# Kernel tuning notes

Hardware: AMD Instinct MI355X
Metric: run time of the kernel (lower is better)

## Reference

```python
"""Two-layer hybrid autoregressive decoder trunk (interleaved + parallel head groups).

Layer 0 (even): x += 1/2 SwiGLU(RMSNorm(x));
                x += W_out [ S5 diagonal SSM + GLU | multi-head latent attention ] (one combined W_in);
                x += 1/2 SwiGLU(RMSNorm(x)).
Layer 1 (odd):  x += 1/2 SwiGLU(RMSNorm(x));
                x += differential attention (partial rotary) on RMSNorm(x);
                x += 1/2 SwiGLU(RMSNorm(x)).
Final RMSNorm.

Inputs: x (BATCH, SEQ, D_MODEL) float32, positions (BATCH, SEQ) int32, weights.
Output: (BATCH, SEQ, D_MODEL).
"""
import math
import jax, jax.numpy as jnp
from jax import lax

D_MODEL = 1024
BATCH = 2
SEQ = 8192
DEPTH = 2

N_EVEN = (DEPTH + 1) // 2
N_ODD = DEPTH // 2
NORM_EPS = 1e-6
Q_BLOCK = 128
D_FF = 2816
S5_WIDTH = D_MODEL // 2
S5_GROUP_CH = 16
S5_GROUPS = S5_WIDTH // S5_GROUP_CH
S5_STATE = 64
S5_DT_MIN = 1e-3
S5_DT_MAX = 1e-1
MLA_HEADS = 8
MLA_NOPE = 64
MLA_ROPE = 32
MLA_V = 64
MLA_Q_LORA = 384
MLA_KV_LORA = 256
MLA_ROPE_THETA = 10000.0
EVEN_IN = S5_WIDTH + MLA_Q_LORA + MLA_KV_LORA + MLA_ROPE
EVEN_MIX = S5_WIDTH + MLA_HEADS * MLA_V
DIFF_HEADS = 8
DIFF_HEAD_DIM = D_MODEL // DIFF_HEADS // 2
DIFF_ROT = DIFF_HEAD_DIM // 4
ROPE_THETA = 500000.0
ODD_IN = 3 * DIFF_HEADS * 2 * DIFF_HEAD_DIM
ODD_MIX = DIFF_HEADS * 2 * DIFF_HEAD_DIM


F32 = jnp.float32


def _rmsnorm(x, g):
    xf = x.astype(F32)
    y = xf * lax.rsqrt(jnp.mean(xf * xf, axis=-1, keepdims=True) + NORM_EPS)
    return (y * g.astype(F32)).astype(x.dtype)


def _swiglu(h, w_gu, w_down):
    g, u = jnp.split(h @ w_gu, 2, axis=-1)
    return (jax.nn.silu(g) * u) @ w_down


def _rope_tables(positions, rot_dim, theta):
    half = rot_dim // 2
    inv = theta ** (-jnp.arange(half, dtype=F32) * 2.0 / rot_dim)
    ang = positions.astype(F32)[..., None] * inv
    return jnp.cos(ang), jnp.sin(ang)


def _apply_rope(x, cos, sin):
    half = cos.shape[-1]
    shape = (cos.shape[0],) + (1,) * (x.ndim - 3) + cos.shape[1:]
    c = cos.reshape(shape)
    s = sin.reshape(shape)
    xf = x.astype(F32)
    x1 = xf[..., :half]
    x2 = xf[..., half:2 * half]
    out = jnp.concatenate([x1 * c - x2 * s, x2 * c + x1 * s, xf[..., 2 * half:]], axis=-1)
    return out.astype(x.dtype)


def _causal_mask(i, s):
    qpos = i * Q_BLOCK + jnp.arange(Q_BLOCK)
    return jnp.arange(s)[None, :] <= qpos[:, None]


def _causal_attention(q, k, v):
    bsz, nh, s, dk = q.shape
    dv = v.shape[-1]
    nb = s // Q_BLOCK
    scale = dk ** -0.5
    qb = q.reshape(bsz, nh, nb, Q_BLOCK, dk).transpose(2, 0, 1, 3, 4)

    def block(args):
        qi, i = args
        sc = jnp.einsum('bhqd,bhkd->bhqk', qi, k).astype(F32) * scale
        sc = jnp.where(_causal_mask(i, s), sc, -jnp.inf)
        p = jax.nn.softmax(sc, axis=-1)
        return jnp.einsum('bhqk,bhkd->bhqd', p.astype(v.dtype), v)

    o = lax.map(block, (qb, jnp.arange(nb)))
    return o.transpose(1, 2, 0, 3, 4).reshape(bsz, nh, s, dv)


def _diff_attention(q, k, v, lam):
    bsz, nh, _, s, d = q.shape
    dv = v.shape[-1]
    nb = s // Q_BLOCK
    scale = d ** -0.5
    qb = q.reshape(bsz, nh, 2, nb, Q_BLOCK, d).transpose(3, 0, 1, 2, 4, 5)

    def block(args):
        qi, i = args
        sc = jnp.einsum('bhmqd,bhmkd->bhmqk', qi, k).astype(F32) * scale
        sc = jnp.where(_causal_mask(i, s), sc, -jnp.inf)
        p = jax.nn.softmax(sc, axis=-1)
        w = p[:, :, 0] - lam * p[:, :, 1]
        return jnp.einsum('bhqk,bhkd->bhqd', w.astype(v.dtype), v)

    o = lax.map(block, (qb, jnp.arange(nb)))
    return o.transpose(1, 2, 0, 3, 4).reshape(bsz, nh, s, dv)


def _s5(u, lam_re, lam_im, log_dt, b_re, b_im, c_re, c_im, d_skip, w_glu, b_glu):
    bsz, s, _ = u.shape
    uf = u.astype(F32).reshape(bsz, s, S5_GROUPS, S5_GROUP_CH)
    dt = jnp.exp(log_dt.astype(F32))[:, None]
    lr = lam_re.astype(F32)
    li = lam_im.astype(F32)
    mag = jnp.exp(lr * dt)
    ang = li * dt
    ab_re = mag * jnp.cos(ang)
    ab_im = mag * jnp.sin(ang)
    den = lr * lr + li * li
    nr = ab_re - 1.0
    f_re = (nr * lr + ab_im * li) / den
    f_im = (ab_im * lr - nr * li) / den
    br = b_re.astype(F32)
    bi = b_im.astype(F32)
    bb_re = f_re[..., None] * br - f_im[..., None] * bi
    bb_im = f_re[..., None] * bi + f_im[..., None] * br
    bu_re = jnp.einsum('bsgh,gph->sbgp', uf, bb_re)
    bu_im = jnp.einsum('bsgh,gph->sbgp', uf, bb_im)
    a_re = jnp.broadcast_to(ab_re[None, None], (s, 1, S5_GROUPS, S5_STATE))
    a_im = jnp.broadcast_to(ab_im[None, None], (s, 1, S5_GROUPS, S5_STATE))

    def combine(e_i, e_j):
        ar_i, ai_i, xr_i, xi_i = e_i
        ar_j, ai_j, xr_j, xi_j = e_j
        return (ar_j * ar_i - ai_j * ai_i,
                ar_j * ai_i + ai_j * ar_i,
                ar_j * xr_i - ai_j * xi_i + xr_j,
                ar_j * xi_i + ai_j * xr_i + xi_j)

    _, _, x_re, x_im = lax.associative_scan(combine, (a_re, a_im, bu_re, bu_im), axis=0)
    y = (jnp.einsum('sbgp,ghp->bsgh', x_re, c_re.astype(F32))
         - jnp.einsum('sbgp,ghp->bsgh', x_im, c_im.astype(F32))
         + d_skip.astype(F32) * uf)
    g = jax.nn.gelu(y.reshape(bsz, s, S5_WIDTH))
    out = g * jax.nn.sigmoid(g @ w_glu.astype(F32) + b_glu.astype(F32))
    return out.astype(u.dtype)


def _even_mixer(h, cos_m, sin_m, w_in, lam_re, lam_im, log_dt, b_re, b_im, c_re, c_im,
                d_skip, w_glu, b_glu, q_norm, w_uq, kv_norm, w_ukv, w_out):
    bsz, s, _ = h.shape
    proj = h @ w_in
    u, c_q, c_kv, k_rope = jnp.split(
        proj, [S5_WIDTH, S5_WIDTH + MLA_Q_LORA, S5_WIDTH + MLA_Q_LORA + MLA_KV_LORA], axis=-1)
    s5_out = _s5(u, lam_re, lam_im, log_dt, b_re, b_im, c_re, c_im, d_skip, w_glu, b_glu)
    q = (_rmsnorm(c_q, q_norm) @ w_uq).reshape(bsz, s, MLA_HEADS, MLA_NOPE + MLA_ROPE).transpose(0, 2, 1, 3)
    kv = (_rmsnorm(c_kv, kv_norm) @ w_ukv).reshape(bsz, s, MLA_HEADS, MLA_NOPE + MLA_V).transpose(0, 2, 1, 3)
    k_nope, v = kv[..., :MLA_NOPE], kv[..., MLA_NOPE:]
    q_pe = _apply_rope(q[..., MLA_NOPE:], cos_m, sin_m)
    k_pe = _apply_rope(k_rope, cos_m, sin_m)[:, None]
    q_full = jnp.concatenate([q[..., :MLA_NOPE], q_pe], axis=-1)
    k_full = jnp.concatenate([k_nope, jnp.broadcast_to(k_pe, (bsz, MLA_HEADS, s, MLA_ROPE))], axis=-1)
    o = _causal_attention(q_full, k_full, v)
    o = o.transpose(0, 2, 1, 3).reshape(bsz, s, MLA_HEADS * MLA_V)
    return jnp.concatenate([s5_out, o], axis=-1) @ w_out


def _odd_mixer(h, cos_t, sin_t, layer_idx, w_in, lq1, lk1, lq2, lk2, subln, w_out):
    bsz, s, _ = h.shape
    q, k, v = jnp.split(h @ w_in, 3, axis=-1)
    q = q.reshape(bsz, s, DIFF_HEADS, 2, DIFF_HEAD_DIM).transpose(0, 2, 3, 1, 4)
    k = k.reshape(bsz, s, DIFF_HEADS, 2, DIFF_HEAD_DIM).transpose(0, 2, 3, 1, 4)
    v = v.reshape(bsz, s, DIFF_HEADS, 2 * DIFF_HEAD_DIM).transpose(0, 2, 1, 3)
    q = _apply_rope(q, cos_t, sin_t)
    k = _apply_rope(k, cos_t, sin_t)
    lam_init = 0.8 - 0.6 * math.exp(-0.3 * layer_idx)
    lam = (jnp.exp(jnp.sum(lq1.astype(F32) * lk1.astype(F32)))
           - jnp.exp(jnp.sum(lq2.astype(F32) * lk2.astype(F32))) + lam_init)
    o = _diff_attention(q, k, v, lam)
    o = _rmsnorm(o, subln) * (1.0 - lam_init)
    o = o.transpose(0, 2, 1, 3).reshape(bsz, s, ODD_MIX)
    return o @ w_out


def setup_inputs(seed: int = 0) -> dict:
    key = jax.random.key(seed)
    ks = iter(jax.random.split(key, 32))

    def nrm(shape, scale):
        return jax.random.normal(next(ks), shape, F32) * scale

    def gain(shape):
        return 1.0 + nrm(shape, 0.02)

    G, P, H = S5_GROUPS, S5_STATE, S5_GROUP_CH
    x = nrm((BATCH, SEQ, D_MODEL), 1.0)
    positions = jnp.broadcast_to(jnp.arange(SEQ, dtype=jnp.int32)[None, :], (BATCH, SEQ))
    ffn_norm = gain((DEPTH, 2, D_MODEL))
    ffn_w_gu = nrm((DEPTH, 2, D_MODEL, 2 * D_FF), D_MODEL ** -0.5)
    ffn_w_down = nrm((DEPTH, 2, D_FF, D_MODEL), D_FF ** -0.5)
    ev_norm = gain((N_EVEN, D_MODEL))
    ev_w_in = nrm((N_EVEN, D_MODEL, EVEN_IN), D_MODEL ** -0.5)
    s5_lambda_re = -0.5 + nrm((N_EVEN, G, P), 0.01)
    s5_lambda_im = jnp.pi * jnp.arange(P, dtype=F32)[None, None, :] + nrm((N_EVEN, G, P), 0.01)
    s5_log_dt = jax.random.uniform(next(ks), (N_EVEN, G), F32,
                                   minval=math.log(S5_DT_MIN), maxval=math.log(S5_DT_MAX))
    s5_b_re = nrm((N_EVEN, G, P, H), (2 * H) ** -0.5)
    s5_b_im = nrm((N_EVEN, G, P, H), (2 * H) ** -0.5)
    s5_c_re = nrm((N_EVEN, G, H, P), P ** -0.5)
    s5_c_im = nrm((N_EVEN, G, H, P), P ** -0.5)
    s5_d = nrm((N_EVEN, G, H), 1.0)
    s5_w_glu = nrm((N_EVEN, S5_WIDTH, S5_WIDTH), S5_WIDTH ** -0.5)
    s5_b_glu = nrm((N_EVEN, S5_WIDTH), 0.01)
    mla_q_norm = gain((N_EVEN, MLA_Q_LORA))
    mla_w_uq = nrm((N_EVEN, MLA_Q_LORA, MLA_HEADS * (MLA_NOPE + MLA_ROPE)), MLA_Q_LORA ** -0.5)
    mla_kv_norm = gain((N_EVEN, MLA_KV_LORA))
    mla_w_ukv = nrm((N_EVEN, MLA_KV_LORA, MLA_HEADS * (MLA_NOPE + MLA_V)), MLA_KV_LORA ** -0.5)
    ev_w_out = nrm((N_EVEN, EVEN_MIX, D_MODEL), EVEN_MIX ** -0.5)
    od_norm = gain((N_ODD, D_MODEL))
    od_w_in = nrm((N_ODD, D_MODEL, ODD_IN), D_MODEL ** -0.5)
    diff_lq1 = nrm((N_ODD, DIFF_HEAD_DIM), 0.1)
    diff_lk1 = nrm((N_ODD, DIFF_HEAD_DIM), 0.1)
    diff_lq2 = nrm((N_ODD, DIFF_HEAD_DIM), 0.1)
    diff_lk2 = nrm((N_ODD, DIFF_HEAD_DIM), 0.1)
    diff_subln = gain((N_ODD, 2 * DIFF_HEAD_DIM))
    od_w_out = nrm((N_ODD, ODD_MIX, D_MODEL), ODD_MIX ** -0.5)
    final_norm = gain((D_MODEL,))
    return {"x": x, "positions": positions, "ffn_norm": ffn_norm, "ffn_w_gu": ffn_w_gu,
            "ffn_w_down": ffn_w_down, "ev_norm": ev_norm, "ev_w_in": ev_w_in,
            "s5_lambda_re": s5_lambda_re, "s5_lambda_im": s5_lambda_im, "s5_log_dt": s5_log_dt,
            "s5_b_re": s5_b_re, "s5_b_im": s5_b_im, "s5_c_re": s5_c_re, "s5_c_im": s5_c_im,
            "s5_d": s5_d, "s5_w_glu": s5_w_glu, "s5_b_glu": s5_b_glu, "mla_q_norm": mla_q_norm,
            "mla_w_uq": mla_w_uq, "mla_kv_norm": mla_kv_norm, "mla_w_ukv": mla_w_ukv,
            "ev_w_out": ev_w_out, "od_norm": od_norm, "od_w_in": od_w_in, "diff_lq1": diff_lq1,
            "diff_lk1": diff_lk1, "diff_lq2": diff_lq2, "diff_lk2": diff_lk2,
            "diff_subln": diff_subln, "od_w_out": od_w_out, "final_norm": final_norm}


def reference(x, positions, ffn_norm, ffn_w_gu, ffn_w_down, ev_norm, ev_w_in, s5_lambda_re,
              s5_lambda_im, s5_log_dt, s5_b_re, s5_b_im, s5_c_re, s5_c_im, s5_d, s5_w_glu,
              s5_b_glu, mla_q_norm, mla_w_uq, mla_kv_norm, mla_w_ukv, ev_w_out, od_norm, od_w_in,
              diff_lq1, diff_lk1, diff_lq2, diff_lk2, diff_subln, od_w_out, final_norm):
    cos_t, sin_t = _rope_tables(positions, DIFF_ROT, ROPE_THETA)
    cos_m, sin_m = _rope_tables(positions, MLA_ROPE, MLA_ROPE_THETA)
    for l in range(DEPTH):
        x = x + 0.5 * _swiglu(_rmsnorm(x, ffn_norm[l, 0]), ffn_w_gu[l, 0], ffn_w_down[l, 0])
        i = l // 2
        if l % 2 == 0:
            h = _rmsnorm(x, ev_norm[i])
            x = x + _even_mixer(h, cos_m, sin_m, ev_w_in[i], s5_lambda_re[i], s5_lambda_im[i],
                                s5_log_dt[i], s5_b_re[i], s5_b_im[i], s5_c_re[i], s5_c_im[i],
                                s5_d[i], s5_w_glu[i], s5_b_glu[i], mla_q_norm[i], mla_w_uq[i],
                                mla_kv_norm[i], mla_w_ukv[i], ev_w_out[i])
        else:
            h = _rmsnorm(x, od_norm[i])
            x = x + _odd_mixer(h, cos_t, sin_t, l, od_w_in[i], diff_lq1[i], diff_lk1[i],
                               diff_lq2[i], diff_lk2[i], diff_subln[i], od_w_out[i])
        x = x + 0.5 * _swiglu(_rmsnorm(x, ffn_norm[l, 1]), ffn_w_gu[l, 1], ffn_w_down[l, 1])
    return _rmsnorm(x, final_norm)
```

## Files before the change

kernel.hip:

```cpp
#include <hip/hip_runtime.h>
#include <hip/hip_cooperative_groups.h>
#include <cstdio>
#include <cstdint>
namespace cg = cooperative_groups;
__device__ __forceinline__ int opaque_tid() { int t = threadIdx.x; asm volatile("" : "+v"(t)); return t; }
namespace pg8 {
#define PG8_LAS __attribute__((address_space(3)))
typedef unsigned short bf16_t;
typedef short bf16x8 __attribute__((ext_vector_type(8)));
typedef float f32x4 __attribute__((ext_vector_type(4)));
typedef unsigned u32x4 __attribute__((ext_vector_type(4)));
constexpr int BM = 256, BK = 64, HALF = 128, HTB = HALF * BK * 2  , STAGE_BYTES = 8 * HTB, NXCD = 8, WGM = 8;

__host__ __device__ __forceinline__ int lds_byte(int r, int c) { const int st = (r >> 4) * 2 + (c >> 5), rr = r & 15, cc = c & 31, ob = rr * 64 + cc * 2; return st * 1024 + (ob ^ (((ob >> 9) & 1) << 5)); }
__host__ __device__ __forceinline__ void stage_rc(int b, int& R, int& C) { const int st = b / 1024, sb = b % 1024, swz = sb ^ (((sb >> 9) & 1) << 5); R = (st >> 1) * 16 + swz / 64; C = (st & 1) * 32 + (swz % 64) / 2; }
__host__ __device__ __forceinline__ int perm32(int rho) { const int n = rho >> 4, i = rho & 15; return 8 * (i >> 2) + 4 * n + (i & 3); }

struct Unit { int pm, pn; };
struct Gemm { const bf16_t* A; const bf16_t* Bt; int M, N, K, lda, ldb; };

struct StaticOrder {
    int nM, nN, nwg, G, c;
    __host__ __device__ void init(int M, int N, int G_, int c_) { nM = M / BM; nN = N / BM; nwg = nM * nN; G = G_; c = c_; }
    __host__ __device__ bool next(int i, Unit& u) const {
        const long L = (long)i * G + c; if (L >= nwg) return false;
        int wgid = (int)L; { const int q = nwg / NXCD, r = nwg % NXCD, xcd = wgid % NXCD, off = wgid / NXCD; wgid = (xcd < r ? xcd * (q + 1) : r * (q + 1) + (xcd - r) * q) + off; }
        const int nig = WGM * nN, gid = wgid / nig, fm = gid * WGM, gsz = (nM - fm) < WGM ? (nM - fm) : WGM;
        u.pm = fm + ((wgid % nig) % gsz); u.pn = (wgid % nig) / gsz; return true;
    }
    __device__ __forceinline__ void a_ready(const Unit&) const {}
    __device__ __forceinline__ void done(const Unit&) const {}
};
template <class Epi, class Sched, bool ALIGN_EPI = false, bool SP2 = false>
__device__ __forceinline__ void gemm_phase(PG8_LAS unsigned char* lds, const Gemm g, const Sched& S, const Epi& E) {
    const int tid = opaque_tid(), wid = __builtin_amdgcn_readfirstlane(tid >> 6), lane = tid & 63, wr = wid >> 2, wc = wid & 3, fr = lane & 15, fq = lane >> 4;
    int nt_ = g.K / BK; asm volatile("" : "+s"(nt_)); const int nt = nt_;
    unsigned voffA[2], voffB[2];
#pragma unroll
    for (int i = 0; i < 2; ++i) { int R, C; stage_rc(tid * 16 + i * 8192, R, C); const int Rb = Epi::PERM ? ((R & ~31) + perm32(R & 31)) : R;
        voffA[i] = (unsigned)(R * g.lda + C) * 2u; voffB[i] = (unsigned)(Rb * g.ldb + C) * 2u; }
    const size_t kstep = (size_t)(BK * 2);
    const size_t hstepA = (size_t)HALF * g.lda * 2, hstepB = (size_t)HALF * g.ldb * 2;
    const size_t tstepA = 2 * hstepA, tstepB = 2 * hstepB;
    const unsigned ldsw = (unsigned)wid * 1024u;
    const int aoff = lds_byte(wr * 64 + fr, fq * 8), boff = lds_byte(wc * 32 + fr, fq * 8);
#define PG8_SA(b, h) (((b) * 2 + (h)) * HTB)
#define PG8_SB(b, h) ((4 + (b) * 2 + (h)) * HTB)
#define PG8_STAGE(bufoff, gbase, voff) do { _Pragma("unroll") for (int _i = 0; _i < 2; ++_i) \
        __builtin_amdgcn_global_load_lds((const unsigned*)((const char*)(gbase) + (voff)[_i]), (PG8_LAS unsigned*)(lds + (bufoff) + ldsw + _i * 8192), 16, 0, 0); } while (0)
#define PG8_LDA(dst, b, h) do { _Pragma("unroll") for (int m = 0; m < 4; ++m) _Pragma("unroll") for (int k = 0; k < 2; ++k) dst[m][k] = *(const PG8_LAS bf16x8*)(lds + PG8_SA(b, h) + aoff + m * 2048 + k * 1024); } while (0)
#define PG8_LDB(dst, b, h) do { _Pragma("unroll") for (int n = 0; n < 2; ++n) _Pragma("unroll") for (int k = 0; k < 2; ++k) dst[n][k] = *(const PG8_LAS bf16x8*)(lds + PG8_SB(b, h) + boff + n * 2048 + k * 1024); } while (0)
#define PG8_MMA(ai, bj, At, Bt) do { __builtin_amdgcn_s_setprio(1); _Pragma("unroll") for (int m = 0; m < 4; ++m) _Pragma("unroll") for (int n = 0; n < 2; ++n) _Pragma("unroll") for (int k = 0; k < 2; ++k) \
        acc[ai][bj][m][n] = __builtin_amdgcn_mfma_f32_16x16x32_bf16(Bt[n][k], At[m][k], acc[ai][bj][m][n], 0, 0, 0); __builtin_amdgcn_s_setprio(0); } while (0)
#define PG8_WAIT_V(n) asm volatile("s_waitcnt vmcnt(" #n ")" ::: "memory")
#define PG8_WAIT_L(n) asm volatile("s_waitcnt lgkmcnt(" #n ")" ::: "memory")
#define PG8_BAR __builtin_amdgcn_s_barrier()
#define PG8_SCHED __builtin_amdgcn_sched_barrier(0)
    Unit cur, nxt; int ui = 0;
    if (!S.next(0, cur)) return;
    f32x4 acc[2][2][4][2];
#pragma unroll
    for (int a = 0; a < 2; ++a)
#pragma unroll
        for (int b = 0; b < 2; ++b)
#pragma unroll
            for (int m = 0; m < 4; ++m)
#pragma unroll
                for (int n = 0; n < 2; ++n) acc[a][b][m][n] = (f32x4){0.f, 0.f, 0.f, 0.f};
    bf16x8 At[4][2], B0[2][2], B1[2][2];
    const char* cA = (const char*)g.A + (size_t)cur.pm * tstepA; const char* cB = (const char*)g.Bt + (size_t)cur.pn * tstepB;
    S.a_ready(cur);
    if constexpr (SP2) {
        PG8_STAGE(PG8_SB(0, 0), cB, voffB); PG8_STAGE(PG8_SB(0, 1), cB + hstepB, voffB); PG8_STAGE(PG8_SA(0, 0), cA, voffA); PG8_STAGE(PG8_SA(0, 1), cA + hstepA, voffA);
        if (wr == 1) PG8_BAR;
        PG8_WAIT_V(2); PG8_BAR;
        PG8_STAGE(PG8_SB(1, 0), cB + kstep, voffB); PG8_STAGE(PG8_SA(1, 0), cA + kstep, voffA); PG8_STAGE(PG8_SB(1, 1), cB + hstepB + kstep, voffB);
        PG8_WAIT_V(6); PG8_BAR;
    } else {
        PG8_STAGE(PG8_SB(0, 0), cB, voffB); PG8_STAGE(PG8_SA(0, 0), cA, voffA); PG8_STAGE(PG8_SB(0, 1), cB + hstepB, voffB); PG8_STAGE(PG8_SA(0, 1), cA + hstepA, voffA);
        if (wr == 1) PG8_BAR;
        PG8_WAIT_V(4); PG8_BAR;
        PG8_STAGE(PG8_SB(1, 0), cB + kstep, voffB); PG8_STAGE(PG8_SA(1, 0), cA + kstep, voffA); PG8_STAGE(PG8_SB(1, 1), cB + hstepB + kstep, voffB);
        PG8_WAIT_V(6); PG8_BAR;
    }
    for (;;) {
        const bool has_next = S.next(ui + 1, nxt);
        const char* nA = has_next ? (const char*)g.A + (size_t)nxt.pm * tstepA : cA; const char* nB = has_next ? (const char*)g.Bt + (size_t)nxt.pn * tstepB : cB;
        for (int t = 0; t < nt; t += 2) {
            const bool last = (t == nt - 2);
            const char* a1 = cA + (size_t)(t + 1) * kstep;
            const char* a2 = last ? nA : cA + (size_t)(t + 2) * kstep; const char* b2 = last ? nB : cB + (size_t)(t + 2) * kstep;
            const char* a3 = a2 + kstep; const char* b3 = b2 + kstep;
            if (last && has_next) S.a_ready(nxt);
            if constexpr (SP2) {
            PG8_LDB(B0, 0, 0); PG8_LDB(B1, 0, 1); PG8_SCHED; PG8_LDA(At, 0, 0); PG8_STAGE(PG8_SA(1, 1), a1 + hstepA, voffA);
            PG8_WAIT_V(8); PG8_WAIT_L(0); PG8_BAR; PG8_MMA(0, 0, At, B0); PG8_MMA(0, 1, At, B1); PG8_BAR; PG8_SCHED;
            PG8_LDA(At, 0, 1); PG8_STAGE(PG8_SB(0, 0), b2, voffB); PG8_STAGE(PG8_SB(0, 1), b2 + hstepB, voffB); PG8_STAGE(PG8_SA(0, 0), a2, voffA);
            PG8_WAIT_V(8); PG8_WAIT_L(0); PG8_BAR; PG8_MMA(1, 0, At, B0); PG8_MMA(1, 1, At, B1); PG8_BAR; PG8_SCHED;
            PG8_LDB(B0, 1, 0); PG8_LDB(B1, 1, 1); PG8_SCHED; PG8_LDA(At, 1, 0); PG8_STAGE(PG8_SA(0, 1), a2 + hstepA, voffA);
            PG8_WAIT_V(8); PG8_WAIT_L(0); PG8_BAR; PG8_MMA(0, 0, At, B0); PG8_MMA(0, 1, At, B1); PG8_BAR; PG8_SCHED;
            PG8_LDA(At, 1, 1); PG8_STAGE(PG8_SB(1, 0), b3, voffB); PG8_STAGE(PG8_SB(1, 1), b3 + hstepB, voffB); PG8_STAGE(PG8_SA(1, 0), a3, voffA);
            PG8_WAIT_V(8); PG8_WAIT_L(0); PG8_BAR; PG8_MMA(1, 0, At, B0); PG8_MMA(1, 1, At, B1); PG8_BAR; PG8_SCHED;
            } else {
            PG8_LDB(B0, 0, 0); PG8_SCHED; PG8_LDA(At, 0, 0); PG8_STAGE(PG8_SA(1, 1), a1 + hstepA, voffA);
            PG8_WAIT_L(8); PG8_BAR; PG8_WAIT_L(0); PG8_MMA(0, 0, At, B0); PG8_BAR; PG8_SCHED;
            PG8_LDB(B1, 0, 1); PG8_STAGE(PG8_SB(0, 0), b2, voffB);
            PG8_BAR; PG8_WAIT_L(0); PG8_MMA(0, 1, At, B1); PG8_BAR;
            PG8_LDA(At, 0, 1); PG8_STAGE(PG8_SA(0, 0), a2, voffA);
            PG8_BAR; PG8_WAIT_L(0); PG8_MMA(1, 0, At, B0); PG8_BAR; PG8_SCHED;
            PG8_STAGE(PG8_SB(0, 1), b2 + hstepB, voffB);
            PG8_WAIT_V(6); PG8_BAR; PG8_MMA(1, 1, At, B1); PG8_BAR;
            PG8_LDB(B0, 1, 0); PG8_SCHED; PG8_LDA(At, 1, 0); PG8_STAGE(PG8_SA(0, 1), a2 + hstepA, voffA);
            PG8_WAIT_L(8); PG8_BAR; PG8_WAIT_L(0); PG8_MMA(0, 0, At, B0); PG8_BAR; PG8_SCHED;
            PG8_LDB(B1, 1, 1); PG8_STAGE(PG8_SB(1, 0), b3, voffB);
            PG8_BAR; PG8_WAIT_L(0); PG8_MMA(0, 1, At, B1); PG8_BAR;
            PG8_LDA(At, 1, 1); PG8_STAGE(PG8_SA(1, 0), a3, voffA);
            PG8_BAR; PG8_WAIT_L(0); PG8_MMA(1, 0, At, B0); PG8_BAR; PG8_SCHED;
            PG8_STAGE(PG8_SB(1, 1), b3 + hstepB, voffB);
            PG8_WAIT_V(6); PG8_BAR; PG8_MMA(1, 1, At, B1); PG8_BAR;
            }
        }
        if constexpr (ALIGN_EPI) { if (wr == 0) PG8_BAR; }
        if constexpr (!Epi::AFTER_DRAIN) { E(acc, cur, wr, wc, fr, fq); S.done(cur); }
        if (!has_next) break;
#pragma unroll
        for (int a = 0; a < 2; ++a)
#pragma unroll
            for (int b = 0; b < 2; ++b)
#pragma unroll
                for (int m = 0; m < 4; ++m)
#pragma unroll
                    for (int n = 0; n < 2; ++n) acc[a][b][m][n] = (f32x4){0.f, 0.f, 0.f, 0.f};
        cur = nxt; cA = nA; cB = nB; ++ui;
        if constexpr (ALIGN_EPI) { if (wr == 1) PG8_BAR; }
    }
    PG8_WAIT_V(0);
    if constexpr (!ALIGN_EPI) { if (wr == 0) PG8_BAR; }
    PG8_BAR;
    if constexpr (Epi::AFTER_DRAIN) { E.fused(acc, cur, wr, wc, fr, fq, lds, wid, lane); S.done(cur); }
#undef PG8_SA
#undef PG8_SB
#undef PG8_STAGE
#undef PG8_LDA
#undef PG8_LDB
#undef PG8_MMA
#undef PG8_WAIT_V
#undef PG8_WAIT_L
#undef PG8_BAR
#undef PG8_SCHED
}
}
#define LAS __attribute__((address_space(3)))
typedef unsigned short bf16_t;
typedef short bf16x8 __attribute__((ext_vector_type(8)));
typedef float f32x4 __attribute__((ext_vector_type(4)));
typedef float f32x2 __attribute__((ext_vector_type(2)));
typedef float f32x16 __attribute__((ext_vector_type(16)));
typedef unsigned u32x4 __attribute__((ext_vector_type(4)));
typedef unsigned u32x2 __attribute__((ext_vector_type(2)));
typedef __bf16 bf16x2_t __attribute__((ext_vector_type(2)));
using pg8::Unit;

constexpr int T_ = 16384, S_ = 8192, D_ = 1024, FF_ = 2816;
constexpr float EPS = 1e-6f, LOG2E = 1.4426950408889634f;
constexpr float QSCALE1 = 0.10206207261596575f * LOG2E;
constexpr float QSCALE2 = 0.125f * LOG2E;
constexpr float LAM_INIT = 0.35550906759096934f;
constexpr size_t MiB = 1u << 20;
constexpr size_t WS_SS = 0, WS_S5P = 1 * MiB, WS_ROPE = 2 * MiB;
constexpr size_t WS_WGU = 6 * MiB, WS_WD = 50 * MiB, WS_WEVIN = 72 * MiB, WS_WUQ = 75 * MiB, WS_WUKV = 76 * MiB, WS_WGLU = 77 * MiB, WS_WEVOUT = 78 * MiB, WS_WODIN = 80 * MiB, WS_WODOUT = 86 * MiB;
constexpr size_t WS_XB = 88 * MiB, WS_OV = 120 * MiB;
constexpr size_t WS_ACT = WS_OV;
constexpr size_t WS_U = WS_OV, WS_CQ = WS_OV + 32 * MiB, WS_CKV = WS_OV + 44 * MiB, WS_KPE = WS_OV + 52 * MiB, WS_Q1 = WS_OV + 53 * MiB, WS_K1 = WS_OV + 77 * MiB, WS_VT1 = WS_OV + 101 * MiB,
                 WS_ST = WS_OV + 117 * MiB, WS_G = WS_OV + 121 * MiB, WS_MIX = WS_OV + 137 * MiB;
constexpr size_t WS_Q2 = WS_OV, WS_K2 = WS_OV + 32 * MiB, WS_VT2 = WS_OV + 64 * MiB, WS_OA = WS_OV + 96 * MiB, WS_O1S = WS_OV + 128 * MiB;
constexpr size_t WS_END = 289 * MiB;
constexpr int LDS_BYTES = 135168;

__constant__ float INV_M[16] = {1.000000000e+00f, 5.623413252e-01f, 3.162277660e-01f, 1.778279410e-01f, 1.000000000e-01f, 5.623413252e-02f, 3.162277660e-02f, 1.778279410e-02f,
                                1.000000000e-02f, 5.623413252e-03f, 3.162277660e-03f, 1.778279410e-03f, 1.000000000e-03f, 5.623413252e-04f, 3.162277660e-04f, 1.778279410e-04f};
__constant__ float INV_T[8] = {1.000000000e+00f, 1.939227447e-01f, 3.760603093e-02f, 7.292664737e-03f, 1.414213562e-03f, 2.742481757e-04f, 5.318295897e-05f, 1.031338538e-05f};

__device__ __forceinline__ unsigned pk2(float lo, float hi) { f32x2 v = {lo, hi}; bf16x2_t b = __builtin_convertvector(v, bf16x2_t); return __builtin_bit_cast(unsigned, b); }
__device__ __forceinline__ float bf2f(unsigned h) { return __builtin_bit_cast(float, h << 16); }
__device__ __forceinline__ float wave_sum(float v) {
#pragma unroll
    for (int o = 1; o < 64; o <<= 1) v += __shfl_xor(v, o);
    return v;
}
__device__ __forceinline__ void wave_lds_sync() { asm volatile("s_waitcnt lgkmcnt(0)" ::: "memory"); __builtin_amdgcn_wave_barrier(); }
__device__ __forceinline__ float sigmoidf_(float v) { return __builtin_amdgcn_rcpf(1.f + __builtin_amdgcn_exp2f(-v * LOG2E)); }
typedef __attribute__((address_space(1))) void* gvoidp;
__device__ __forceinline__ gvoidp ldptr(const LAS unsigned long long* tab, int i) { const unsigned long long v = tab[i]; const unsigned lo = __builtin_amdgcn_readfirstlane((unsigned)v), hi = __builtin_amdgcn_readfirstlane((unsigned)(v >> 32)); return (gvoidp)(((unsigned long long)hi << 32) | lo); }
__device__ __forceinline__ int swap23(int s) { return (s & ~12) | ((s & 4) << 1) | ((s & 8) >> 1); }

struct EpiSwiglu { static constexpr bool PERM = true, AFTER_DRAIN = false;
    bf16_t* O; const float* ss;
    __device__ __forceinline__ void operator()(const f32x4 (&acc)[2][2][4][2], const Unit& u, int wr, int wc, int fr, int fq) const {
        const int row0 = u.pm * 256 + wr * 64 + fr, col0 = u.pn * 128 + wc * 32 + 8 * fq;
#pragma unroll
        for (int ai = 0; ai < 2; ++ai)
#pragma unroll
            for (int m = 0; m < 4; ++m) { int row = row0 + ai * 128 + m * 16; asm volatile("" : "+v"(row) :: "memory"); const float rs = __builtin_amdgcn_rsqf(ss[row] * (1.f / D_) + EPS);
                float a[8];
#pragma unroll
                for (int n = 0; n < 2; ++n)
#pragma unroll
                    for (int i = 0; i < 4; ++i) { const float g = acc[ai][0][m][n][i] * rs, uu = acc[ai][1][m][n][i] * rs; a[4 * n + i] = g * sigmoidf_(g) * uu; }
                u32x4 w = {pk2(a[0], a[1]), pk2(a[2], a[3]), pk2(a[4], a[5]), pk2(a[6], a[7])};
                *(u32x4*)(O + (size_t)row * FF_ + col0) = w; }
    }
};
struct EpiResid { static constexpr bool PERM = true, AFTER_DRAIN = false;
    const float* Xin; float* Xout; bf16_t* XB; float* ssout; float sc;
    __device__ __forceinline__ void operator()(const f32x4 (&acc)[2][2][4][2], const Unit& u, int wr, int wc, int fr, int fq) const {
        const int row0 = u.pm * 256 + wr * 64 + fr, col0 = u.pn * 256 + wc * 32 + 8 * fq;
#pragma unroll
        for (int ai = 0; ai < 2; ++ai)
#pragma unroll
            for (int m = 0; m < 4; ++m) { int row = row0 + ai * 128 + m * 16; asm volatile("" : "+v"(row) :: "memory"); float sq = 0.f;
#pragma unroll
                for (int bj = 0; bj < 2; ++bj) { const size_t off = (size_t)row * D_ + col0 + bj * 128;
                    f32x4 x0 = *(const f32x4*)(Xin + off), x1 = *(const f32x4*)(Xin + off + 4);
                    x0 = x0 + acc[ai][bj][m][0] * sc; x1 = x1 + acc[ai][bj][m][1] * sc;
                    *(f32x4*)(Xout + off) = x0; *(f32x4*)(Xout + off + 4) = x1;
                    if (XB) { u32x4 w = {pk2(x0[0], x0[1]), pk2(x0[2], x0[3]), pk2(x1[0], x1[1]), pk2(x1[2], x1[3])}; *(u32x4*)(XB + off) = w; }
                    sq += (x0[0] * x0[0] + x0[1] * x0[1]) + (x0[2] * x0[2] + x0[3] * x0[3]) + (x1[0] * x1[0] + x1[1] * x1[1]) + (x1[2] * x1[2] + x1[3] * x1[3]); }
                if (ssout) { sq += __shfl_xor(sq, 16); sq += __shfl_xor(sq, 32); if (fq == 0) atomicAdd(ssout + row, sq); } }
    }
};
__device__ __forceinline__ void rope8(float (&v)[8], f32x4 c4, f32x4 s4) {
#pragma unroll
    for (int e = 0; e < 4; ++e) { const float x1 = v[2 * e], x2 = v[2 * e + 1]; v[2 * e] = x1 * c4[e] - x2 * s4[e]; v[2 * e + 1] = x2 * c4[e] + x1 * s4[e]; }
}
struct EpiEvIn { static constexpr bool PERM = true, AFTER_DRAIN = false;
    const float* ss; float* U; bf16_t* CQ; bf16_t* CKV; bf16_t* KPE; float* ssq; float* sskv; const float* cosm; const float* sinm;
    __device__ __forceinline__ void operator()(const f32x4 (&acc)[2][2][4][2], const Unit& u, int wr, int wc, int fr, int fq) const {
        const int row0 = u.pm * 256 + wr * 64 + fr;
#pragma unroll
        for (int ai = 0; ai < 2; ++ai)
#pragma unroll
            for (int m = 0; m < 4; ++m) { int row = row0 + ai * 128 + m * 16; asm volatile("" : "+v"(row) :: "memory"); const float rs = __builtin_amdgcn_rsqf(ss[row] * (1.f / D_) + EPS);
                float sq = 0.f, skv = 0.f;
#pragma unroll
                for (int bj = 0; bj < 2; ++bj) { const int col = u.pn * 256 + bj * 128 + wc * 32 + 8 * fq;
                    float v[8];
#pragma unroll
                    for (int n = 0; n < 2; ++n)
#pragma unroll
                        for (int i = 0; i < 4; ++i) v[4 * n + i] = acc[ai][bj][m][n][i] * rs;
                    if (col < 512) { float* p = U + (size_t)row * 512 + col; *(f32x4*)p = (f32x4){v[0], v[1], v[2], v[3]}; *(f32x4*)(p + 4) = (f32x4){v[4], v[5], v[6], v[7]}; }
                    else if (col < 896) { u32x4 w = {pk2(v[0], v[1]), pk2(v[2], v[3]), pk2(v[4], v[5]), pk2(v[6], v[7])}; *(u32x4*)(CQ + (size_t)row * 384 + (col - 512)) = w;
#pragma unroll
                        for (int i = 0; i < 8; ++i) sq += v[i] * v[i]; }
                    else if (col < 928) { const int i0 = (col - 896) >> 1;
                        const f32x4 c4 = *(const f32x4*)(cosm + (size_t)row * 16 + i0), s4 = *(const f32x4*)(sinm + (size_t)row * 16 + i0); rope8(v, c4, s4);
                        u32x4 w = {pk2(v[0], v[1]), pk2(v[2], v[3]), pk2(v[4], v[5]), pk2(v[6], v[7])}; *(u32x4*)(KPE + (size_t)row * 32 + (col - 896)) = w; }
                    else if (col >= 1024) { u32x4 w = {pk2(v[0], v[1]), pk2(v[2], v[3]), pk2(v[4], v[5]), pk2(v[6], v[7])}; *(u32x4*)(CKV + (size_t)row * 256 + (col - 1024)) = w;
#pragma unroll
                        for (int i = 0; i < 8; ++i) skv += v[i] * v[i]; } }
                if (u.pn == 2 || u.pn == 3) { sq += __shfl_xor(sq, 16); sq += __shfl_xor(sq, 32); if (fq == 0) atomicAdd(ssq + row, sq); }
                if (u.pn == 4) { skv += __shfl_xor(skv, 16); skv += __shfl_xor(skv, 32); if (fq == 0) atomicAdd(sskv + row, skv); } }
    }
};
struct EpiQ { static constexpr bool PERM = true, AFTER_DRAIN = false;
    const float* ssq; bf16_t* Q1; const float* cosm; const float* sinm;
    __device__ __forceinline__ void operator()(const f32x4 (&acc)[2][2][4][2], const Unit& u, int wr, int wc, int fr, int fq) const {
        const int row0 = u.pm * 256 + wr * 64 + fr;
#pragma unroll
        for (int ai = 0; ai < 2; ++ai)
#pragma unroll
            for (int m = 0; m < 4; ++m) { int row = row0 + ai * 128 + m * 16; asm volatile("" : "+v"(row) :: "memory"); const float rs = __builtin_amdgcn_rsqf(ssq[row] * (1.f / 384.f) + EPS) * QSCALE1;
                const int b = row >> 13, s = row & (S_ - 1);
#pragma unroll
                for (int bj = 0; bj < 2; ++bj) { const int col = u.pn * 256 + bj * 128 + wc * 32 + 8 * fq, h = col / 96, j = col - h * 96;
                    float v[8];
#pragma unroll
                    for (int n = 0; n < 2; ++n)
#pragma unroll
                        for (int i = 0; i < 4; ++i) v[4 * n + i] = acc[ai][bj][m][n][i] * rs;
                    if (j >= 64) { const int i0 = (j - 64) >> 1; const f32x4 c4 = *(const f32x4*)(cosm + (size_t)row * 16 + i0), s4 = *(const f32x4*)(sinm + (size_t)row * 16 + i0); rope8(v, c4, s4); }
                    u32x4 w = {pk2(v[0], v[1]), pk2(v[2], v[3]), pk2(v[4], v[5]), pk2(v[6], v[7])};
                    *(u32x4*)(Q1 + ((size_t)(b * 8 + h) * S_ + s) * 96 + j) = w; } }
    }
};
struct EpiKV { static constexpr bool PERM = true, AFTER_DRAIN = false;
    const float* sskv; bf16_t* K1; bf16_t* VT1; const bf16_t* KPE;
    __device__ __forceinline__ void operator()(const f32x4 (&acc)[2][2][4][2], const Unit& u, int wr, int wc, int fr, int fq) const {
        const int row0 = u.pm * 256 + wr * 64 + fr;
#pragma unroll
        for (int ai = 0; ai < 2; ++ai)
#pragma unroll
            for (int m = 0; m < 4; ++m) { int row = row0 + ai * 128 + m * 16; asm volatile("" : "+v"(row) :: "memory"); const float rs = __builtin_amdgcn_rsqf(sskv[row] * (1.f / 256.f) + EPS);
                const int b = row >> 13, s = row & (S_ - 1);
#pragma unroll
                for (int bj = 0; bj < 2; ++bj) { const int col = u.pn * 256 + bj * 128 + wc * 32 + 8 * fq, h = col >> 7, j = col & 127;
                    float v[8];
#pragma unroll
                    for (int n = 0; n < 2; ++n)
#pragma unroll
                        for (int i = 0; i < 4; ++i) v[4 * n + i] = acc[ai][bj][m][n][i] * rs;
                    if (j < 64) { bf16_t* kp = K1 + ((size_t)(b * 8 + h) * S_ + s) * 96;
                        u32x4 w = {pk2(v[0], v[1]), pk2(v[2], v[3]), pk2(v[4], v[5]), pk2(v[6], v[7])}; *(u32x4*)(kp + j) = w;
                        if (j < 32) *(u32x4*)(kp + 64 + j) = *(const u32x4*)(KPE + (size_t)row * 32 + j); }
                    else { bf16_t* vp = VT1 + (((size_t)(b * 8 + h) * (S_ / 64) + (s >> 6)) * 64 + (j - 64)) * 64 + swap23(s & 63);
#pragma unroll
                        for (int i = 0; i < 8; i += 2) { const unsigned w = pk2(v[i], v[i + 1]); vp[i * 64] = (bf16_t)(w & 0xffffu); vp[(i + 1) * 64] = (bf16_t)(w >> 16); } } } }
    }
};
struct EpiGlu { static constexpr bool PERM = true, AFTER_DRAIN = false;
    const bf16_t* G; const float* bias; bf16_t* MIX;
    __device__ __forceinline__ void operator()(const f32x4 (&acc)[2][2][4][2], const Unit& u, int wr, int wc, int fr, int fq) const {
        const int row0 = u.pm * 256 + wr * 64 + fr;
#pragma unroll
        for (int bj = 0; bj < 2; ++bj) { const int col = u.pn * 256 + bj * 128 + wc * 32 + 8 * fq;
            const f32x4 b0 = *(const f32x4*)(bias + col), b1 = *(const f32x4*)(bias + col + 4);
#pragma unroll
            for (int ai = 0; ai < 2; ++ai)
#pragma unroll
                for (int m = 0; m < 4; ++m) { int row = row0 + ai * 128 + m * 16; asm volatile("" : "+v"(row) :: "memory");
                    const u32x4 gw = *(const u32x4*)(G + (size_t)row * 512 + col);
                    const f32x4 z0 = acc[ai][bj][m][0] + b0, z1 = acc[ai][bj][m][1] + b1; float o[8];
#pragma unroll
                    for (int i = 0; i < 4; ++i) { const unsigned ww = gw[i]; o[2 * i] = bf2f(ww & 0xffffu); o[2 * i + 1] = bf2f(ww >> 16); }
#pragma unroll
                    for (int i = 0; i < 4; ++i) { o[i] *= sigmoidf_(z0[i]); o[4 + i] *= sigmoidf_(z1[i]); }
                    u32x4 w = {pk2(o[0], o[1]), pk2(o[2], o[3]), pk2(o[4], o[5]), pk2(o[6], o[7])};
                    *(u32x4*)(MIX + (size_t)row * D_ + col) = w; } }
    }
};
struct EpiOdIn { static constexpr bool PERM = true, AFTER_DRAIN = false;
    const float* ss; bf16_t* Q2; bf16_t* K2; bf16_t* VT2; const float* cost; const float* sint;
    __device__ __forceinline__ void operator()(const f32x4 (&acc)[2][2][4][2], const Unit& u, int wr, int wc, int fr, int fq) const {
        const int row0 = u.pm * 256 + wr * 64 + fr; const int sec = u.pn >> 2;
#pragma unroll
        for (int ai = 0; ai < 2; ++ai)
#pragma unroll
            for (int m = 0; m < 4; ++m) { int row = row0 + ai * 128 + m * 16; asm volatile("" : "+v"(row) :: "memory"); float rs = __builtin_amdgcn_rsqf(ss[row] * (1.f / D_) + EPS); if (sec == 0) rs *= QSCALE2;
                const int b = row >> 13, s = row & (S_ - 1);
#pragma unroll
                for (int bj = 0; bj < 2; ++bj) { const int cc = (u.pn & 3) * 256 + bj * 128 + wc * 32 + 8 * fq, h = cc >> 7, wi = cc & 127;
                    float v[8];
#pragma unroll
                    for (int n = 0; n < 2; ++n)
#pragma unroll
                        for (int i = 0; i < 4; ++i) v[4 * n + i] = acc[ai][bj][m][n][i] * rs;
                    if (sec < 2) { const int mi = wi >> 6, d = wi & 63;
                        if (d < 16) { const int i0 = d >> 1; const f32x4 c4 = *(const f32x4*)(cost + (size_t)row * 8 + i0), s4 = *(const f32x4*)(sint + (size_t)row * 8 + i0); rope8(v, c4, s4); }
                        u32x4 w = {pk2(v[0], v[1]), pk2(v[2], v[3]), pk2(v[4], v[5]), pk2(v[6], v[7])};
                        bf16_t* base = sec == 0 ? Q2 : K2; *(u32x4*)(base + ((size_t)((b * 8 + h) * 2 + mi) * S_ + s) * 64 + d) = w; }
                    else { bf16_t* vp = VT2 + (((size_t)(b * 8 + h) * (S_ / 64) + (s >> 6)) * 128 + wi) * 64 + swap23(s & 63);
#pragma unroll
                        for (int i = 0; i < 8; i += 2) { const unsigned w = pk2(v[i], v[i + 1]); vp[i * 64] = (bf16_t)(w & 0xffffu); vp[(i + 1) * 64] = (bf16_t)(w >> 16); } } } }
    }
};
__device__ __forceinline__ int perm_src(int n, int mode) {
    if (mode == 1) return (n >> 1) + ((n & 1) << 4);
    if (mode == 2) return n < 16 ? ((n >> 1) + ((n & 1) << 3)) : n;
    return n;
}
__device__ __forceinline__ void tr_item(const float* __restrict__ W, int K, int Ns, int n0s, int pmode, const float* __restrict__ gain, bf16_t* __restrict__ WT, int n0d, int k0, LAS float* scr, int lane) {
    const int c = lane & 7;
    if (n0s < 0) {
#pragma unroll
        for (int j = 0; j < 4; ++j) { const int n = (lane >> 3) + 8 * j; *(u32x4*)(WT + (size_t)(n0d + n) * K + k0 + 8 * c) = (u32x4){0u, 0u, 0u, 0u}; }
        return; }
    float wv[32];
#pragma unroll
    for (int i = 0; i < 32; ++i) wv[i] = W[(size_t)(k0 + 2 * i + (lane >> 5)) * Ns + n0s + (lane & 31)];
#pragma unroll
    for (int i = 0; i < 32; ++i) { const int kk = 2 * i + (lane >> 5); float v = wv[i]; if (gain) v *= gain[k0 + kk]; scr[kk * 33 + (lane & 31)] = v; }
    wave_lds_sync();
#pragma unroll
    for (int j = 0; j < 4; ++j) { const int n = (lane >> 3) + 8 * j; const LAS float* s = scr + (8 * c) * 33 + perm_src(n, pmode);
        u32x4 o; o.x = pk2(s[0 * 33], s[1 * 33]); o.y = pk2(s[2 * 33], s[3 * 33]); o.z = pk2(s[4 * 33], s[5 * 33]); o.w = pk2(s[6 * 33], s[7 * 33]);
        *(u32x4*)(WT + (size_t)(n0d + n) * K + k0 + 8 * c) = o; }
    wave_lds_sync();
}
__device__ __forceinline__ void map_block(int mode, int n0d, int& n0s, int& pm) {
    pm = 0; n0s = n0d;
    if (mode == 1) { const int tile = n0d >> 8, w = n0d & 255; n0s = (w < 128) ? (tile * 128 + w) : (FF_ + tile * 128 + (w - 128)); }
    else if (mode == 2) { if (n0d < 896) n0s = n0d; else if (n0d == 896) { n0s = 1152; pm = 1; } else if (n0d < 1024) n0s = -1; else n0s = n0d - 1024 + 896; }
    else if (mode == 3) { if (((n0d >> 5) % 3) == 2) pm = 1; }
    else if (mode == 4) { if (n0d < 2048 && (n0d & 63) == 0) pm = 2; }
}

struct Args { const void* in[31]; float* out; unsigned char* ws; int ph_lo, ph_hi; };

template <int DK>
__device__ __forceinline__ void attn_qk(f32x16& p0, f32x16& p1, const LAS unsigned char* kb, const bf16x8 (&qf)[DK / 16], int q, int hi) {
    constexpr int KP = DK * 2 + 16;
#pragma unroll
    for (int r = 0; r < 16; ++r) { p0[r] = 0.f; p1[r] = 0.f; }
#pragma unroll
    for (int ks = 0; ks < DK / 16; ++ks) {
        const bf16x8 k0 = *(const LAS bf16x8*)(kb + q * KP + ks * 32 + hi * 16);
        const bf16x8 k1 = *(const LAS bf16x8*)(kb + (32 + q) * KP + ks * 32 + hi * 16);
        p0 = __builtin_amdgcn_mfma_f32_32x32x16_bf16(k0, qf[ks], p0, 0, 0, 0);
        p1 = __builtin_amdgcn_mfma_f32_32x32x16_bf16(k1, qf[ks], p1, 0, 0, 0);
    }
}
template <int DV>
__device__ __forceinline__ void attn_prep(f32x16& p0, f32x16& p1, f32x16 (&o)[DV / 32], float& mhat, float& lrun, f32x16& negm, bool first, int jb, int w, int q, int hi) {
    if (jb >= 0) { const int kvb = 64 * jb + 4 * hi, qrel = 32 * w + q;
#pragma unroll
        for (int r = 0; r < 16; ++r) { const int kv = kvb + (r & 3) + 8 * (r >> 2); if (kv > qrel) p0[r] = -INFINITY; if (kv + 32 > qrel) p1[r] = -INFINITY; } }
    float tm = fmaxf(p0[0], p1[0]);
#pragma unroll
    for (int r = 1; r < 16; ++r) tm = fmaxf(tm, fmaxf(p0[r], p1[r]));
    { auto rr = __builtin_amdgcn_permlane32_swap(__float_as_uint(tm), __float_as_uint(tm), false, false); tm = fmaxf(__uint_as_float(rr[0]), __uint_as_float(rr[1])); }
    if (first || __any(tm > 6.f)) { const float delta = first ? tm : fmaxf(tm, 0.f), alpha = first ? 1.f : __builtin_amdgcn_exp2f(-delta); mhat += delta; lrun *= alpha;
#pragma unroll
        for (int r = 0; r < 16; ++r) { p0[r] -= delta; p1[r] -= delta; negm[r] = -mhat; }
#pragma unroll
        for (int blk = 0; blk < DV / 32; ++blk)
#pragma unroll
            for (int r = 0; r < 16; ++r) o[blk][r] *= alpha; }
}
template <int DV>
__device__ __forceinline__ void attn_exp_pv(const f32x16& p0, const f32x16& p1, f32x16 (&o)[DV / 32], float mhat, float& lrun, const LAS unsigned char* vb, int q, int hi) {
    constexpr int VP = 144;
    float ls = 0.f;
#pragma unroll
    for (int j = 0; j < 4; ++j) { float e[8];
#pragma unroll
        for (int i = 0; i < 8; ++i) { const float sv = (j < 2) ? p0[8 * (j & 1) + i] : p1[8 * (j & 1) + i]; e[i] = __builtin_amdgcn_exp2f(sv - mhat); }
        ls += ((e[0] + e[1]) + (e[2] + e[3])) + ((e[4] + e[5]) + (e[6] + e[7]));
        u32x4 pa = {pk2(e[0], e[1]), pk2(e[2], e[3]), pk2(e[4], e[5]), pk2(e[6], e[7])}; const bf16x8 pw = __builtin_bit_cast(bf16x8, pa);
#pragma unroll
        for (int blk = 0; blk < DV / 32; ++blk) { const bf16x8 a = *(const LAS bf16x8*)(vb + (32 * blk + q) * VP + (16 * j + 8 * hi) * 2);
            o[blk] = __builtin_amdgcn_mfma_f32_32x32x16_bf16(a, pw, o[blk], 0, 0, 0); } }
    lrun += ls;
}
template <int DK, int DV>
__device__ __forceinline__ void attn_fused(f32x16& n0, f32x16& n1, const f32x16& p0, const f32x16& p1, f32x16 (&o)[DV / 32], float mhat, float& lrun, const LAS unsigned char* kb, const LAS unsigned char* vb,
                                           const bf16x8 (&qf)[DK / 16], const f32x16& negm, int q, int hi) {
    constexpr int KP = DK * 2 + 16, VP = 144, NKS = DK / 16, NB = DV / 32;
    constexpr int KMAX = (NKS + 3) / 4;
    constexpr bool PFV = DV <= 64;
    n0 = negm; n1 = negm;
    float ls = 0.f;
    bf16x8 kc0[KMAX], kc1[KMAX], vc[NB], kn0[KMAX], kn1[KMAX], vn[NB];
#define ATT_RD_SLICE(j, k0a, k1a, va) do { _Pragma("unroll") for (int i_ = 0; i_ < KMAX; ++i_) { const int ks_ = ((j) * NKS) / 4 + i_; if (ks_ < (((j) + 1) * NKS) / 4) { \
            if (PFV) { k0a[i_] = *(const LAS bf16x8*)(kb + q * KP + ks_ * 32 + hi * 16); k1a[i_] = *(const LAS bf16x8*)(kb + (32 + q) * KP + ks_ * 32 + hi * 16); } } } \
        if (PFV) { _Pragma("unroll") for (int blk_ = 0; blk_ < NB; ++blk_) va[blk_] = *(const LAS bf16x8*)(vb + (32 * blk_ + q) * VP + (16 * (j) + 8 * hi) * 2); } } while (0)
    ATT_RD_SLICE(0, kc0, kc1, vc);
#pragma unroll
    for (int j = 0; j < 4; ++j) {
        if (j < 3) ATT_RD_SLICE(j + 1, kn0, kn1, vn);
#pragma unroll
        for (int i = 0; i < KMAX; ++i) { const int ks = (j * NKS) / 4 + i; if (ks < ((j + 1) * NKS) / 4) {
            const bf16x8 ka_ = PFV ? kc0[i] : *(const LAS bf16x8*)(kb + q * KP + ks * 32 + hi * 16), kb_ = PFV ? kc1[i] : *(const LAS bf16x8*)(kb + (32 + q) * KP + ks * 32 + hi * 16);
            n0 = __builtin_amdgcn_mfma_f32_32x32x16_bf16(ka_, qf[ks], n0, 0, 0, 0);
            n1 = __builtin_amdgcn_mfma_f32_32x32x16_bf16(kb_, qf[ks], n1, 0, 0, 0); } }
        float e[8];
#pragma unroll
        for (int i = 0; i < 8; ++i) { const float sv = (j < 2) ? p0[8 * (j & 1) + i] : p1[8 * (j & 1) + i]; e[i] = __builtin_amdgcn_exp2f(sv); }
        ls += ((e[0] + e[1]) + (e[2] + e[3])) + ((e[4] + e[5]) + (e[6] + e[7]));
        u32x4 pa = {pk2(e[0], e[1]), pk2(e[2], e[3]), pk2(e[4], e[5]), pk2(e[6], e[7])}; const bf16x8 pw = __builtin_bit_cast(bf16x8, pa);
#pragma unroll
        for (int blk = 0; blk < NB; ++blk) { const bf16x8 va_ = PFV ? vc[blk] : *(const LAS bf16x8*)(vb + (32 * blk + q) * VP + (16 * j + 8 * hi) * 2);
            o[blk] = __builtin_amdgcn_mfma_f32_32x32x16_bf16(va_, pw, o[blk], 0, 0, 0); }
        __builtin_amdgcn_sched_barrier(0);
        if (j < 3) {
#pragma unroll
            for (int i = 0; i < KMAX; ++i) if (PFV) { kc0[i] = kn0[i]; kc1[i] = kn1[i]; }
#pragma unroll
            for (int blk = 0; blk < NB; ++blk) if (PFV) vc[blk] = vn[blk]; }
    }
#undef ATT_RD_SLICE
    lrun += ls;
}
template <int DK, int DV>
__device__ __forceinline__ void attn_unit(const bf16_t* __restrict__ Qh, const bf16_t* __restrict__ Kh, const bf16_t* __restrict__ Vth, int qb, LAS unsigned char* lds, f32x16 (&o)[DV / 32]) {
    constexpr int KP = DK * 2 + 16, VP = 144, KBYTES = 64 * KP, VBYTES = DV * VP, VOFF = 2 * KBYTES;
    constexpr int KC = DK / 8, KCH = 64 * KC, KN = (KCH + 511) / 512, VN = DV * 8 / 512;
    const int tid = opaque_tid(), lane = tid & 63, w = __builtin_amdgcn_readfirstlane(tid >> 6), q = lane & 31, hi = lane >> 5;
    bf16x8 qf[DK / 16];
    { const bf16_t* qp = Qh + (size_t)(qb * 256 + w * 32 + q) * DK + hi * 8;
#pragma unroll
      for (int ks = 0; ks < DK / 16; ++ks) qf[ks] = *(const bf16x8*)(qp + ks * 16); }
#pragma unroll
    for (int blk = 0; blk < DV / 32; ++blk)
#pragma unroll
        for (int r = 0; r < 16; ++r) o[blk][r] = 0.f;
    float mhat = 0.f, lrun = 0.f;
    f32x16 negm;
#pragma unroll
    for (int r = 0; r < 16; ++r) negm[r] = 0.f;
    const int NT = 4 * qb + 4, NTw = NT - 3 + (w >> 1);
    constexpr int DUMMY_OFF = 2 * KBYTES + 2 * VBYTES;
    const int dummy = DUMMY_OFF + tid * 16;
    int kl[KN], vl[VN]; unsigned kg[KN];
#pragma unroll
    for (int i = 0; i < KN; ++i) { const int c = tid + 512 * i; const bool ok = c < KCH; const int cc = ok ? c : KCH - 1; kl[i] = ok ? (cc / KC) * KP + (cc % KC) * 16 : -1; kg[i] = (unsigned)cc * 8u; }
#pragma unroll
    for (int i = 0; i < VN; ++i) { const int c = tid + 512 * i, d = c >> 3, cc = c & 7; vl[i] = VOFF + d * VP + cc * 16; }
    u32x4 kra[KN], vra[VN], krb[KN], vrb[VN];
#define ATT_GLOAD_K(t, kr) do { const int tt_ = (t) < NT ? (t) : NT - 1; _Pragma("unroll") for (int i_ = 0; i_ < KN; ++i_) kr[i_] = *(const u32x4*)(Kh + (size_t)tt_ * 64 * DK + kg[i_]); } while (0)
#define ATT_GLOAD_V(t, vr) do { const int tt_ = (t) < NT ? (t) : NT - 1; _Pragma("unroll") for (int i_ = 0; i_ < VN; ++i_) vr[i_] = *(const u32x4*)(Vth + (size_t)tt_ * (DV * 64) + (size_t)(tid + 512 * i_) * 8); } while (0)
#define ATT_LSTORE_K(slot, kr, valid) do { _Pragma("unroll") for (int i_ = 0; i_ < KN; ++i_) { const int a_ = ((valid) && kl[i_] >= 0) ? (slot) * KBYTES + kl[i_] : dummy; *(LAS u32x4*)(lds + a_) = kr[i_]; } } while (0)
#define ATT_LSTORE_V(slot, vr, valid) do { _Pragma("unroll") for (int i_ = 0; i_ < VN; ++i_) { const int a_ = (valid) ? (slot) * VBYTES + vl[i_] : dummy; *(LAS u32x4*)(lds + a_) = vr[i_]; } } while (0)
    ATT_GLOAD_K(0, kra); ATT_GLOAD_V(0, vra); ATT_GLOAD_K(1, krb); ATT_LSTORE_K(0, kra, true); ATT_LSTORE_V(0, vra, true); ATT_LSTORE_K(1, krb, true);
    ATT_GLOAD_K(2, krb); ATT_GLOAD_V(1, vrb);
    __syncthreads();
    f32x16 sa0, sa1, sb0, sb1;
    attn_qk<DK>(sa0, sa1, lds, qf, q, hi);
    asm volatile("s_waitcnt lgkmcnt(0)\n\ts_barrier" ::: "memory");
#define ATT_STAGE_LD(t, krl, vrl) do { ATT_GLOAD_K((t) + 3, krl); ATT_GLOAD_V((t) + 2, vrl); } while (0)
#define ATT_STAGE_ST(t, par, krs, vrs) do { ATT_LSTORE_K(par, krs, (t) + 2 < NT); ATT_LSTORE_V((par) ^ 1, vrs, (t) + 1 < NT); } while (0)
#define ATT_BAR() asm volatile("s_waitcnt lgkmcnt(0)\n\ts_barrier" ::: "memory")
#define ATT_STEP(t, c0, c1, n0, n1, par, krl, vrl, krs, vrs) do { \
        ATT_STAGE_LD(t, krl, vrl); \
        attn_prep<DV>(c0, c1, o, mhat, lrun, negm, (t) == 0, (t) - (NT - 4), w, q, hi); \
        attn_fused<DK, DV>(n0, n1, c0, c1, o, mhat, lrun, lds + ((par) ^ 1) * KBYTES, lds + VOFF + (par) * VBYTES, qf, negm, q, hi); \
        ATT_STAGE_ST(t, par, krs, vrs); \
        ATT_BAR(); } while (0)
    const int NTw2 = (NTw + 1) & ~1;
    int t = 0;
    for (; t < NTw2; t += 2) {
        ATT_STEP(t, sa0, sa1, sb0, sb1, 0, kra, vra, krb, vrb);
        ATT_STEP(t + 1, sb0, sb1, sa0, sa1, 1, krb, vrb, kra, vra);
    }
    for (; t < NT; t += 2) {
        ATT_STAGE_LD(t, kra, vra); ATT_STAGE_ST(t, 0, krb, vrb); ATT_BAR();
        ATT_STAGE_LD(t + 1, krb, vrb); ATT_STAGE_ST(t + 1, 1, kra, vra); ATT_BAR();
    }
#undef ATT_STAGE_LD
#undef ATT_STAGE_ST
#undef ATT_STEP
#undef ATT_GLOAD_K
#undef ATT_GLOAD_V
#undef ATT_LSTORE_K
#undef ATT_LSTORE_V
    { auto rr = __builtin_amdgcn_permlane32_swap(__float_as_uint(lrun), __float_as_uint(lrun), false, false); lrun = __uint_as_float(rr[0]) + __uint_as_float(rr[1]); }
    const float inv = 1.f / lrun;
#pragma unroll
    for (int blk = 0; blk < DV / 32; ++blk)
#pragma unroll
        for (int r = 0; r < 16; ++r) o[blk][r] *= inv;
}


__device__ __forceinline__ f32x2 cmadd(f32x2 a, f32x2 x, f32x2 b) { f32x2 r; r.x = a.x * x.x - a.y * x.y + b.x; r.y = a.x * x.y + a.y * x.x + b.y; return r; }
template <bool PASSC>
__device__ __forceinline__ void s5_pass(LAS unsigned char* lds, const float* __restrict__ U, const f32x2* __restrict__ AB, const f32x2* __restrict__ ABL, const f32x2* __restrict__ BB, f32x2* ST,
                                        const float* __restrict__ c_re, const float* __restrict__ c_im, const float* __restrict__ dsk, bf16_t* Gout, int gw, int NGW, int w, int lane) {
    LAS float* ut = (LAS float*)(lds + w * 8448);
    LAS bf16_t* xt = (LAS bf16_t*)(lds + w * 8448 + 4096);
    for (int it = gw; it < 8192; it += NGW) {
        const int bg = it >> 7, c = ((it & 127) + 32 * (it >> 11)) & 127, b = bg >> 5, g = bg & 31;
        const int e = g * 64 + lane;
        const f32x2 ab = AB[e];
        f32x2 bb[16];
        { const f32x4* bp = (const f32x4*)(BB + (size_t)e * 16);
#pragma unroll
          for (int i = 0; i < 8; ++i) { const f32x4 v = bp[i]; bb[2 * i] = (f32x2){v[0], v[1]}; bb[2 * i + 1] = (f32x2){v[2], v[3]}; } }
        const float* up = U + (size_t)(b * S_ + c * 64) * 512 + g * 16;
#pragma unroll
        for (int j = 0; j < 4; ++j) { const int row = (lane >> 2) + 16 * j; const f32x4 v = *(const f32x4*)(up + (size_t)row * 512 + (lane & 3) * 4); *(LAS f32x4*)(ut + row * 16 + (lane & 3) * 4) = v; }
        f32x2 x = {0.f, 0.f};
        bf16x8 cfr[4]; f32x4 dsk4 = {0.f, 0.f, 0.f, 0.f};
        if (PASSC) {
            const f32x2 al = ABL[e]; const f32x2* sp = ST + (size_t)bg * 128 * 64 + lane;
            int j = 0;
            for (; j + 8 <= c; j += 8) { f32x2 sv[8];
#pragma unroll
                for (int i = 0; i < 8; ++i) sv[i] = sp[(size_t)(j + i) * 64];
#pragma unroll
                for (int i = 0; i < 8; ++i) x = cmadd(al, x, sv[i]); }
            for (; j < c; ++j) { const f32x2 s = sp[(size_t)j * 64]; x = cmadd(al, x, s); }
            const int h = lane & 15, kq = lane >> 4;
#pragma unroll
            for (int ks = 0; ks < 4; ++ks) { const float* cp = ((ks < 2) ? c_re : c_im) + (size_t)(g * 16 + h) * 64 + 32 * (ks & 1) + 8 * kq; const float sg = (ks < 2) ? 1.f : -1.f;
                const f32x4 v0 = *(const f32x4*)cp * sg, v1 = *(const f32x4*)(cp + 4) * sg;
                u32x4 wv = {pk2(v0[0], v0[1]), pk2(v0[2], v0[3]), pk2(v1[0], v1[1]), pk2(v1[2], v1[3])}; cfr[ks] = __builtin_bit_cast(bf16x8, wv); }
            dsk4 = *(const f32x4*)(dsk + g * 16 + 4 * kq);
        }
        wave_lds_sync();
        for (int sub = 0; sub < 4; ++sub) {
            for (int t4 = 0; t4 < 16; t4 += 4) {
                f32x4 uv[4][4];
#pragma unroll
                for (int a_ = 0; a_ < 4; ++a_) { const LAS f32x4* ur = (const LAS f32x4*)(ut + (sub * 16 + t4 + a_) * 16);
#pragma unroll
                    for (int k = 0; k < 4; ++k) uv[a_][k] = ur[k]; }
#pragma unroll
                for (int a_ = 0; a_ < 4; ++a_) { f32x2 bq[4];
#pragma unroll
                    for (int k = 0; k < 4; ++k) { bq[k] = bb[4 * k] * uv[a_][k][0];
#pragma unroll
                        for (int i = 1; i < 4; ++i) bq[k] = bq[k] + bb[4 * k + i] * uv[a_][k][i]; }
                    const f32x2 bu = (bq[0] + bq[1]) + (bq[2] + bq[3]);
                    x = cmadd(ab, x, bu);
                    if (PASSC) { const int tt = t4 + a_; const unsigned wv = pk2(x.x, x.y); xt[tt * 136 + lane] = (bf16_t)(wv & 0xffffu); xt[tt * 136 + 64 + lane] = (bf16_t)(wv >> 16); } } }
            if (PASSC) {
                wave_lds_sync();
                f32x4 acc = {0.f, 0.f, 0.f, 0.f};
#pragma unroll
                for (int ks = 0; ks < 4; ++ks) { const bf16x8 bx = *(const LAS bf16x8*)(xt + (lane & 15) * 136 + 32 * ks + 8 * (lane >> 4));
                    acc = __builtin_amdgcn_mfma_f32_16x16x32_bf16(cfr[ks], bx, acc, 0, 0, 0); }
                const int tl = sub * 16 + (lane & 15), kq = lane >> 4;
                const f32x4 uu = *(const LAS f32x4*)(ut + tl * 16 + 4 * kq);
                float gv[4];
#pragma unroll
                for (int i = 0; i < 4; ++i) { const float y = acc[i] + dsk4[i] * uu[i]; const float z = 0.7978845608028654f * (y + 0.044715f * y * y * y);
                    gv[i] = y * __builtin_amdgcn_rcpf(1.f + __builtin_amdgcn_exp2f(-2.f * LOG2E * z)); }
                u32x2 wv = {pk2(gv[0], gv[1]), pk2(gv[2], gv[3])};
                *(u32x2*)(Gout + (size_t)(b * S_ + c * 64 + tl) * 512 + g * 16 + 4 * kq) = wv;
                wave_lds_sync();
            }
        }
        if (!PASSC) ST[((size_t)bg * 128 + c) * 64 + lane] = x;
        wave_lds_sync();
    }
}
constexpr size_t WS_BAR = 640 * 1024, BAR_ZERO_BYTES = 16 * 1024;
#define XB_TMO      128
#define XB_XCNT(j)  (256  + 64 * (j))
#define XB_XSUB(j)  (1280 + 64 * (j))
#define XB_XGEN(j)  (2304 + 64 * (j))
#define XB_TOP      3328
#define XB_TOPGEN   3392
#define XCD_BAR_WORDS 3456
#define XB_SPIN_CAP (1u << 18)

__device__ __forceinline__ unsigned xb_ld(unsigned* p)              { return __hip_atomic_load(p, __ATOMIC_RELAXED, __HIP_MEMORY_SCOPE_AGENT); }
__device__ __forceinline__ unsigned xb_add(unsigned* p, unsigned v) { return __hip_atomic_fetch_add(p, v, __ATOMIC_RELAXED, __HIP_MEMORY_SCOPE_AGENT); }
__device__ __forceinline__ unsigned xb_xcc_id() { return (unsigned)__builtin_amdgcn_s_getreg((3 << 11) | 20) & 0xFu; }
#define XB_SPIN(cond, bar) do { unsigned _sp = 0; while (cond) { __builtin_amdgcn_s_sleep(1); \
    if ((++_sp & 255u) == 0u) { if (xb_ld(&(bar)[XB_TMO])) break; if (_sp > XB_SPIN_CAP) { atomicAdd(&(bar)[XB_TMO], 1u); break; } } } } while (0)

struct XcdBarrier {
    unsigned* bar; unsigned x;
    volatile LAS unsigned* st;
};

__device__ __forceinline__ XcdBarrier xcd_barrier_post(unsigned* bar, volatile LAS unsigned* st) {
    XcdBarrier b; b.bar = bar; b.x = xb_xcc_id(); b.st = st;
    if (threadIdx.x == 0) (void)xb_add(&bar[XB_XCNT(b.x)], 1u);
    return b;
}
__device__ __forceinline__ void xcd_barrier_complete(unsigned* bar, unsigned x, unsigned& nloc, unsigned& nx) {
    const unsigned G = gridDim.x * gridDim.y * gridDim.z;
    unsigned sum, cnt, mine, sp = 0u;
    for (;;) {
        sum = 0u; cnt = 0u; mine = 0u;
#pragma unroll
        for (unsigned j = 0; j < 16; ++j) { const unsigned c = xb_ld(&bar[XB_XCNT(j)]); sum += c; cnt += (c > 0u) ? 1u : 0u; mine = (j == x) ? c : mine; }
        if (sum == G) break;
        __builtin_amdgcn_s_sleep(1);
        if ((++sp & 255u) == 0u) { if (xb_ld(&bar[XB_TMO])) break; if (sp > XB_SPIN_CAP) { atomicAdd(&bar[XB_TMO], 1u); break; } }
    }
    nloc = mine > 0u ? mine : 1u; nx = cnt > 0u ? cnt : 1u;
}

__device__ __forceinline__ void xcd_barrier(const XcdBarrier& b) {
    asm volatile("s_waitcnt vmcnt(0)" ::: "memory");
    __syncthreads();
    if (threadIdx.x == 0) {
        unsigned* bar = b.bar;
        __builtin_amdgcn_s_waitcnt(0);
        unsigned nloc = b.st[0], nx = b.st[1];
        if (nloc == 0u) { xcd_barrier_complete(bar, b.x, nloc, nx); b.st[0] = nloc; b.st[1] = nx; }
        const unsigned old = xb_add(&bar[XB_XSUB(b.x)], 1u);
        const unsigned gen = old / nloc;
        if (old + 1u == (gen + 1u) * nloc) {
            __builtin_amdgcn_fence(__ATOMIC_RELEASE, "agent");
            asm volatile("s_waitcnt vmcnt(0)" ::: "memory");
            const unsigned og = xb_add(&bar[XB_TOP], 1u);
            const unsigned tg = og / nx;
            if (og + 1u == (tg + 1u) * nx) xb_add(&bar[XB_TOPGEN], 1u);
            else XB_SPIN(xb_ld(&bar[XB_TOPGEN]) == tg, bar);
            __builtin_amdgcn_fence(__ATOMIC_ACQUIRE, "agent");
            xb_add(&bar[XB_XGEN(b.x)], 1u);
            asm volatile("s_waitcnt vmcnt(0)" ::: "memory");
        } else {
            XB_SPIN(xb_ld(&bar[XB_XGEN(b.x)]) == gen, bar);
            __builtin_amdgcn_fence(__ATOMIC_ACQUIRE, "agent");
            asm volatile("s_waitcnt vmcnt(0)" ::: "memory");
        }
    }
    __syncthreads();
}

constexpr int N_PHASES = 18;
#ifndef PHMASK
#define PHMASK 0x1fffff
#endif
#define EN(p) (((PHMASK) >> (p)) & 1)
#ifndef REP_FFNA
#define REP_FFNA 1
#endif
#ifndef REP_P0
#define REP_P0 1
#endif
#ifndef REP_S5A
#define REP_S5A 1
#endif
#ifndef REP_SYNC
#define REP_SYNC 1
#endif
#ifndef REP_MLA
#define REP_MLA 1
#endif
#ifndef REP_DIFF
#define REP_DIFF 1
#endif
#ifndef REP_S5C
#define REP_S5C 1
#endif
__global__ void __launch_bounds__(512) mega_fwd(Args a) {
    extern __shared__ __attribute__((aligned(16))) unsigned char lds_raw[];
    LAS unsigned char* lds = (LAS unsigned char*)lds_raw;
    const int G = gridDim.x, bx = blockIdx.x, vcu = (G % 8 == 0) ? (bx % 8) * (G / 8) + bx / 8 : bx;
    LAS unsigned long long* ptab = (LAS unsigned long long*)(lds + 131072);
    if (threadIdx.x == 0) {
        ptab[0] = (unsigned long long)a.in[0];
        ptab[1] = (unsigned long long)a.in[1];
        ptab[2] = (unsigned long long)a.in[2];
        ptab[3] = (unsigned long long)a.in[3];
        ptab[4] = (unsigned long long)a.in[4];
        ptab[5] = (unsigned long long)a.in[5];
        ptab[6] = (unsigned long long)a.in[6];
        ptab[7] = (unsigned long long)a.in[7];
        ptab[8] = (unsigned long long)a.in[8];
        ptab[9] = (unsigned long long)a.in[9];
        ptab[10] = (unsigned long long)a.in[10];
        ptab[11] = (unsigned long long)a.in[11];
        ptab[12] = (unsigned long long)a.in[12];
        ptab[13] = (unsigned long long)a.in[13];
        ptab[14] = (unsigned long long)a.in[14];
        ptab[15] = (unsigned long long)a.in[15];
        ptab[16] = (unsigned long long)a.in[16];
        ptab[17] = (unsigned long long)a.in[17];
        ptab[18] = (unsigned long long)a.in[18];
        ptab[19] = (unsigned long long)a.in[19];
        ptab[20] = (unsigned long long)a.in[20];
        ptab[21] = (unsigned long long)a.in[21];
        ptab[22] = (unsigned long long)a.in[22];
        ptab[23] = (unsigned long long)a.in[23];
        ptab[24] = (unsigned long long)a.in[24];
        ptab[25] = (unsigned long long)a.in[25];
        ptab[26] = (unsigned long long)a.in[26];
        ptab[27] = (unsigned long long)a.in[27];
        ptab[28] = (unsigned long long)a.in[28];
        ptab[29] = (unsigned long long)a.in[29];
        ptab[30] = (unsigned long long)a.in[30];
        ptab[31] = (unsigned long long)a.out; ptab[32] = (unsigned long long)a.ws;
        ((LAS unsigned*)(lds + 131072 + 768))[0] = 0u; ((LAS unsigned*)(lds + 131072 + 768))[1] = 0u; }
    __syncthreads();
    const XcdBarrier xbar = xcd_barrier_post((unsigned*)(a.ws + WS_BAR), (volatile LAS unsigned*)(lds + 131072 + 768));
#define LDP_(i) ldptr(ptab, (i))
#define x_in ((const float*)LDP_(0))
#define positions ((const int*)LDP_(1))
#define ffn_norm ((const float*)LDP_(2))
#define ffn_w_gu ((const float*)LDP_(3))
#define ffn_w_down ((const float*)LDP_(4))
#define ev_norm ((const float*)LDP_(5))
#define ev_w_in ((const float*)LDP_(6))
#define s5_lre ((const float*)LDP_(7))
#define s5_lim ((const float*)LDP_(8))
#define s5_logdt ((const float*)LDP_(9))
#define s5_bre ((const float*)LDP_(10))
#define s5_bim ((const float*)LDP_(11))
#define s5_cre ((const float*)LDP_(12))
#define s5_cim ((const float*)LDP_(13))
#define s5_d ((const float*)LDP_(14))
#define s5_wglu ((const float*)LDP_(15))
#define s5_bglu ((const float*)LDP_(16))
#define q_norm ((const float*)LDP_(17))
#define w_uq ((const float*)LDP_(18))
#define kv_norm ((const float*)LDP_(19))
#define w_ukv ((const float*)LDP_(20))
#define ev_w_out ((const float*)LDP_(21))
#define od_norm ((const float*)LDP_(22))
#define od_w_in ((const float*)LDP_(23))
#define lq1 ((const float*)LDP_(24))
#define lk1 ((const float*)LDP_(25))
#define lq2 ((const float*)LDP_(26))
#define lk2 ((const float*)LDP_(27))
#define subln ((const float*)LDP_(28))
#define od_w_out ((const float*)LDP_(29))
#define final_norm ((const float*)LDP_(30))
#define OUT ((float*)LDP_(31))
#define SS ((float*)(ws + (WS_SS)))
#define AB ((f32x2*)(ws + (WS_S5P)))
#define ABL ((f32x2*)(ws + (WS_S5P + 2048 * 8)))
#define BB ((f32x2*)(ws + (WS_S5P + 4096 * 8)))
#define COSM ((float*)(ws + (WS_ROPE)))
#define SINM ((float*)(ws + (WS_ROPE + T_ * 16 * 4)))
#define COST ((float*)(ws + (WS_ROPE + T_ * 32 * 4)))
#define SINT ((float*)(ws + (WS_ROPE + T_ * 40 * 4)))
#define WGU ((bf16_t*)(ws + (WS_WGU)))
#define WD ((bf16_t*)(ws + (WS_WD)))
#define WEVIN ((bf16_t*)(ws + (WS_WEVIN)))
#define WUQ ((bf16_t*)(ws + (WS_WUQ)))
#define WUKV ((bf16_t*)(ws + (WS_WUKV)))
#define WGLU ((bf16_t*)(ws + (WS_WGLU)))
#define WEVOUT ((bf16_t*)(ws + (WS_WEVOUT)))
#define WODIN ((bf16_t*)(ws + (WS_WODIN)))
#define WODOUT ((bf16_t*)(ws + (WS_WODOUT)))
#define XB ((bf16_t*)(ws + (WS_XB)))
#define ACT ((bf16_t*)(ws + (WS_ACT)))
#define U ((float*)(ws + (WS_U)))
#define CQ ((bf16_t*)(ws + (WS_CQ)))
#define CKV ((bf16_t*)(ws + (WS_CKV)))
#define KPE ((bf16_t*)(ws + (WS_KPE)))
#define Q1 ((bf16_t*)(ws + (WS_Q1)))
#define K1 ((bf16_t*)(ws + (WS_K1)))
#define VT1 ((bf16_t*)(ws + (WS_VT1)))
#define ST ((f32x2*)(ws + (WS_ST)))
#define GB ((bf16_t*)(ws + (WS_G)))
#define MIX ((bf16_t*)(ws + (WS_MIX)))
#define Q2 ((bf16_t*)(ws + (WS_Q2)))
#define K2 ((bf16_t*)(ws + (WS_K2)))
#define VT2 ((bf16_t*)(ws + (WS_VT2)))
#define OA ((bf16_t*)(ws + (WS_OA)))
    for (int ph = a.ph_lo; ph < a.ph_hi; ++ph) {
#define TIDVARS const int tid = opaque_tid(), lane = tid & 63, w = __builtin_amdgcn_readfirstlane(tid >> 6), gw = vcu * 8 + w, gt = bx * 512 + tid; (void)lane; (void)gw; (void)gt
        unsigned char* const ws = (unsigned char*)LDP_(32);
        int Gv = G; asm volatile("" : "+s"(Gv)); const int NGW = Gv * 8, NGT = Gv * 512;
        const bool ffn_a = (ph == 1 || ph == 8 || ph == 10 || ph == 15), ffn_b = (ph == 2 || ph == 9 || ph == 11 || ph == 16);
        if (EN(0) && ph == 0) { for (int rep0_ = 0; rep0_ < REP_P0; ++rep0_) { TIDVARS;
            for (int i = gt; i < 7 * T_; i += NGT) SS[T_ + i] = 0.f;
            LAS float* scr = (LAS float*)(lds + w * 8448);
            constexpr int I_GU = 16 * 176, I_D = 44 * 32, I_EVIN = 16 * 40, I_UQ = 6 * 24, I_UKV = 4 * 32, I_GLU = 8 * 16, I_SQ = 16 * 32, I_ODIN = 16 * 96;
            constexpr int NITEMS = 4 * I_GU + 4 * I_D + I_EVIN + I_UQ + I_UKV + I_GLU + I_SQ + I_ODIN + I_SQ;
            for (int it = gw; it < NITEMS; it += NGW) {
                int r = it; const float* W; const float* gain = nullptr; bf16_t* WT; int K, Ns, Nd, mode = 0;
                if (r < 4 * I_GU) { const int i = r / I_GU; r -= i * I_GU; W = ffn_w_gu + (size_t)i * D_ * 2 * FF_; gain = ffn_norm + i * D_; WT = WGU + (size_t)i * 2 * FF_ * D_; K = D_; Ns = 2 * FF_; Nd = 2 * FF_; mode = 1; }
                else if ((r -= 4 * I_GU) < 4 * I_D) { const int i = r / I_D; r -= i * I_D; W = ffn_w_down + (size_t)i * FF_ * D_; WT = WD + (size_t)i * D_ * FF_; K = FF_; Ns = D_; Nd = D_; }
                else if ((r -= 4 * I_D) < I_EVIN) { W = ev_w_in; gain = ev_norm; WT = WEVIN; K = D_; Ns = 1184; Nd = 1280; mode = 2; }
                else if ((r -= I_EVIN) < I_UQ) { W = w_uq; gain = q_norm; WT = WUQ; K = 384; Ns = 768; Nd = 768; mode = 3; }
                else if ((r -= I_UQ) < I_UKV) { W = w_ukv; gain = kv_norm; WT = WUKV; K = 256; Ns = 1024; Nd = 1024; }
                else if ((r -= I_UKV) < I_GLU) { W = s5_wglu; WT = WGLU; K = 512; Ns = 512; Nd = 512; }
                else if ((r -= I_GLU) < I_SQ) { W = ev_w_out; WT = WEVOUT; K = D_; Ns = D_; Nd = D_; }
                else if ((r -= I_SQ) < I_ODIN) { W = od_w_in; gain = od_norm; WT = WODIN; K = D_; Ns = 3072; Nd = 3072; mode = 4; }
                else { r -= I_ODIN; W = od_w_out; WT = WODOUT; K = D_; Ns = D_; Nd = D_; }
                const int NB = Nd / 32, kb = r / NB, nb = r - kb * NB; int n0s, pm; map_block(mode, nb * 32, n0s, pm);
                tr_item(W, K, Ns, n0s, pm, gain, WT, nb * 32, kb * 64, scr, lane);
            }
            for (int m = gw; m < T_; m += NGW) { const f32x4* xr = (const f32x4*)(x_in + (size_t)m * D_) + lane; float s = 0.f;
#pragma unroll
                for (int j = 0; j < 4; ++j) { const f32x4 v = xr[64 * j]; s += (v[0] * v[0] + v[1] * v[1]) + (v[2] * v[2] + v[3] * v[3]);
                    u32x2 o = {pk2(v[0], v[1]), pk2(v[2], v[3])}; *(u32x2*)(XB + (size_t)m * D_ + (64 * j + lane) * 4) = o; }
                s = wave_sum(s); if (lane == 0) SS[m] = s; }
            for (int e = gt; e < T_ * 24; e += NGT) { const bool mm = e < T_ * 16; const int e2 = mm ? e : e - T_ * 16; const int t = mm ? (e2 >> 4) : (e2 >> 3), i = mm ? (e2 & 15) : (e2 & 7);
                const double ang = (double)positions[t] * (double)(mm ? INV_M[i] : INV_T[i]); const double kk = __builtin_rint(ang * 0.15915494309189535);
                const float r = (float)(ang - kk * 6.283185307179586);
                if (mm) { COSM[e2] = cosf(r); SINM[e2] = sinf(r); } else { COST[e2] = cosf(r); SINT[e2] = sinf(r); } }
            for (int e = gt; e < 2048; e += NGT) { const int g = e >> 6; const float dt = expf(s5_logdt[g]), lr = s5_lre[e], li = s5_lim[e];
                const float mag = expf(lr * dt), ang = li * dt, are = mag * cosf(ang), aim = mag * sinf(ang);
                const float den = lr * lr + li * li, nr = are - 1.f, fre = (nr * lr + aim * li) / den, fim = (aim * lr - nr * li) / den;
                AB[e] = (f32x2){are, aim};
                const float mag64 = expf(lr * dt * 64.f), ang64 = ang * 64.f; ABL[e] = (f32x2){mag64 * cosf(ang64), mag64 * sinf(ang64)};
                for (int h = 0; h < 16; ++h) { const float br = s5_bre[e * 16 + h], bi = s5_bim[e * 16 + h]; BB[e * 16 + h] = (f32x2){fre * br - fim * bi, fre * bi + fim * br}; } }
        } } else if (EN(1) && ffn_a) {
            const int idx = (ph == 1) ? 0 : (ph == 8) ? 1 : (ph == 10) ? 2 : 3; const int si = (ph == 1) ? 0 : (ph == 8) ? 2 : (ph == 10) ? 3 : 5;
            pg8::Gemm g{XB, WGU + (size_t)idx * 2 * FF_ * D_, T_, 2 * FF_, D_, D_, D_}; pg8::StaticOrder S; S.init(T_, 2 * FF_, G, bx);
            EpiSwiglu E{ACT, SS + si * T_};
            for (int rep_ = 0; rep_ < REP_FFNA; ++rep_) { pg8::gemm_phase<EpiSwiglu, pg8::StaticOrder, true, true>(lds, g, S, E); __syncthreads(); }
        } else if (EN(2) && ffn_b) {
            const int idx = (ph == 2) ? 0 : (ph == 9) ? 1 : (ph == 11) ? 2 : 3; const int so = (ph == 2) ? 1 : (ph == 9) ? 3 : (ph == 11) ? 4 : -1;
            pg8::Gemm g{ACT, WD + (size_t)idx * D_ * FF_, T_, D_, FF_, FF_, FF_}; pg8::StaticOrder S; S.init(T_, D_, G, bx);
            EpiResid E{ph == 2 ? x_in : OUT, OUT, so >= 0 ? XB : nullptr, so >= 0 ? SS + so * T_ : nullptr, 0.5f};
            pg8::gemm_phase<EpiResid, pg8::StaticOrder, true, true>(lds, g, S, E);
        } else if (EN(7) && (ph == 7 || ph == 14)) {
            pg8::Gemm g{ph == 7 ? MIX : OA, ph == 7 ? WEVOUT : WODOUT, T_, D_, D_, D_, D_}; pg8::StaticOrder S; S.init(T_, D_, G, bx);
            EpiResid E{OUT, OUT, XB, SS + (ph == 7 ? 2 : 5) * T_, 1.0f};
            pg8::gemm_phase<EpiResid, pg8::StaticOrder, true, true>(lds, g, S, E);
        } else if (EN(3) && ph == 3) {
            pg8::Gemm g{XB, WEVIN, T_, 1280, D_, D_, D_}; pg8::StaticOrder S; S.init(T_, 1280, G, bx);
            EpiEvIn E{SS + 1 * T_, U, CQ, CKV, KPE, SS + 6 * T_, SS + 7 * T_, COSM, SINM};
            pg8::gemm_phase<EpiEvIn, pg8::StaticOrder, true, true>(lds, g, S, E);
        } else if (EN(4) && ph == 4) {
            if (EN(18)) { pg8::Gemm g{CQ, WUQ, T_, 768, 384, 384, 384}; pg8::StaticOrder S; S.init(T_, 768, G, bx);
              EpiQ E{SS + 6 * T_, Q1, COSM, SINM};
              pg8::gemm_phase<EpiQ, pg8::StaticOrder, true, true>(lds, g, S, E); }
            __syncthreads();
            if (EN(19)) { pg8::Gemm g{CKV, WUKV, T_, 1024, 256, 256, 256}; pg8::StaticOrder S; S.init(T_, 1024, G, bx);
              EpiKV E{SS + 7 * T_, K1, VT1, KPE};
              pg8::gemm_phase<EpiKV, pg8::StaticOrder, true, true>(lds, g, S, E); }
            __syncthreads();
            if (EN(20)) for (int rep_ = 0; rep_ < REP_S5A; ++rep_) { TIDVARS; s5_pass<false>(lds, U, AB, ABL, BB, ST, s5_cre, s5_cim, s5_d, GB, gw, NGW, w, lane); }
        } else if (EN(5) && ph == 5) {
            for (int rep_ = 0; rep_ < REP_MLA; ++rep_) for (int i = vcu; i < 256; i += G) { const int bh = i >> 4, s = i & 15;
#pragma unroll 1
                for (int k = 0; k < 2; ++k) { const int qb = k ? s : 31 - s; f32x16 o[2];
                    attn_unit<96, 64>(Q1 + (size_t)bh * S_ * 96, K1 + (size_t)bh * S_ * 96, VT1 + (size_t)bh * 64 * S_, qb, lds, o);
                    TIDVARS; const int q = lane & 31, hi = lane >> 5; const int row = (bh >> 3) * S_ + qb * 256 + w * 32 + q;
                    bf16_t* op = MIX + (size_t)row * D_ + 512 + (bh & 7) * 64;
#pragma unroll
                    for (int blk = 0; blk < 2; ++blk)
#pragma unroll
                        for (int r4 = 0; r4 < 4; ++r4) { u32x2 v = {pk2(o[blk][4 * r4], o[blk][4 * r4 + 1]), pk2(o[blk][4 * r4 + 2], o[blk][4 * r4 + 3])}; *(u32x2*)(op + 32 * blk + 8 * r4 + 4 * hi) = v; } } }
            __syncthreads();
            for (int rep_ = 0; rep_ < REP_S5C; ++rep_) { TIDVARS; s5_pass<true>(lds, U, AB, ABL, BB, ST, s5_cre, s5_cim, s5_d, GB, gw, NGW, w, lane); }
        } else if (EN(6) && ph == 6) {
            pg8::Gemm g{GB, WGLU, T_, 512, 512, 512, 512}; pg8::StaticOrder S; S.init(T_, 512, G, bx);
            EpiGlu E{GB, s5_bglu, MIX};
            pg8::gemm_phase<EpiGlu, pg8::StaticOrder, true, true>(lds, g, S, E);
        } else if (EN(12) && ph == 12) {
            pg8::Gemm g{XB, WODIN, T_, 3072, D_, D_, D_}; pg8::StaticOrder S; S.init(T_, 3072, G, bx);
            EpiOdIn E{SS + 4 * T_, Q2, K2, VT2, COST, SINT};
            pg8::gemm_phase<EpiOdIn, pg8::StaticOrder, true, true>(lds, g, S, E);
        } else if (EN(13) && ph == 13) {
            float lam;
            { TIDVARS; const float pa = lq1[lane] * lk1[lane], pb = lq2[lane] * lk2[lane]; lam = expf(wave_sum(pa)) - expf(wave_sum(pb)) + LAM_INIT; }
            for (int rep_ = 0; rep_ < REP_DIFF; ++rep_) for (int i = vcu; i < 256; i += G) { const int bh = i >> 4, s = i & 15;
#pragma unroll 1
                for (int k = 0; k < 2; ++k) { const int qb = k ? s : 31 - s; f32x16 o[4];
#define O1S_PTR(tidv) ((f32x4*)(ws + WS_O1S) + (size_t)(bx * 8 + ((tidv) >> 6)) * 16 * 64 + ((tidv) & 63))
#pragma unroll 1
                    for (int mi = 0; mi < 2; ++mi) {
                        attn_unit<64, 128>(Q2 + (size_t)(bh * 2 + mi) * S_ * 64, K2 + (size_t)(bh * 2 + mi) * S_ * 64, VT2 + (size_t)bh * 128 * S_, qb, lds, o);
                        if (mi == 0) { f32x4* o1s = O1S_PTR(opaque_tid());
#pragma unroll
                            for (int blk = 0; blk < 4; ++blk)
#pragma unroll
                                for (int r4 = 0; r4 < 4; ++r4) o1s[(blk * 4 + r4) * 64] = (f32x4){o[blk][4 * r4], o[blk][4 * r4 + 1], o[blk][4 * r4 + 2], o[blk][4 * r4 + 3]}; } }
                    TIDVARS; const f32x4* o1s = O1S_PTR(tid);
                    float sq = 0.f;
#pragma unroll
                    for (int blk = 0; blk < 4; ++blk)
#pragma unroll
                        for (int r4 = 0; r4 < 4; ++r4) { const f32x4 o1v = o1s[(blk * 4 + r4) * 64];
#pragma unroll
                            for (int i = 0; i < 4; ++i) { const float v = o1v[i] - lam * o[blk][4 * r4 + i]; o[blk][4 * r4 + i] = v; sq += v * v; } }
                    sq += __shfl_xor(sq, 32);
                    const float rs = __builtin_amdgcn_rsqf(sq * (1.f / 128.f) + EPS) * (1.f - LAM_INIT);
                    const int q = lane & 31, hi = lane >> 5; const int row = (bh >> 3) * S_ + qb * 256 + w * 32 + q;
                    bf16_t* op = OA + (size_t)row * D_ + (bh & 7) * 128;
#pragma unroll
                    for (int blk = 0; blk < 4; ++blk)
#pragma unroll
                        for (int r4 = 0; r4 < 4; ++r4) { const int d = 32 * blk + 8 * r4 + 4 * hi; const f32x4 gn = *(const f32x4*)(subln + d);
                            u32x2 v = {pk2(o[blk][4 * r4] * rs * gn[0], o[blk][4 * r4 + 1] * rs * gn[1]), pk2(o[blk][4 * r4 + 2] * rs * gn[2], o[blk][4 * r4 + 3] * rs * gn[3])};
                            *(u32x2*)(op + d) = v; } } }
        } else if (EN(17) && ph == 17) { TIDVARS;
            for (int m = gw; m < T_; m += NGW) { f32x4* xr = (f32x4*)(OUT + (size_t)m * D_) + lane; f32x4 v[4]; float s = 0.f;
#pragma unroll
                for (int j = 0; j < 4; ++j) { v[j] = xr[64 * j]; s += (v[j][0] * v[j][0] + v[j][1] * v[j][1]) + (v[j][2] * v[j][2] + v[j][3] * v[j][3]); }
                const float rs = __builtin_amdgcn_rsqf(wave_sum(s) * (1.f / D_) + EPS);
#pragma unroll
                for (int j = 0; j < 4; ++j) { const f32x4 gn = *((const f32x4*)final_norm + 64 * j + lane); xr[64 * j] = v[j] * rs * gn; } }
        }
        if (ph + 1 < a.ph_hi) for (int rs_ = 0; rs_ < REP_SYNC; ++rs_) { if (a.ph_hi > N_PHASES) cg::this_grid().sync(); else xcd_barrier(xbar); }
    }
}

extern "C" void kernel_launch(void* const* d_in, const int* in_sizes, int n_in, void* d_out, int out_size, void* d_ws, size_t ws_size, hipStream_t stream) {
    static int grid = 0;
    if (grid == 0) {
        if (n_in != 31 || out_size != T_ * D_ || ws_size < WS_END) { fprintf(stderr, "kernel_launch: unexpected problem (n_in %d, out %d, ws %zu)\n", n_in, out_size, ws_size); grid = -1; return; }
        int dev = 0, cus = 0, per_cu = 0;
        hipGetDevice(&dev); hipDeviceGetAttribute(&cus, hipDeviceAttributeMultiprocessorCount, dev);
        hipFuncSetAttribute((const void*)mega_fwd, hipFuncAttributeMaxDynamicSharedMemorySize, LDS_BYTES);
        hipOccupancyMaxActiveBlocksPerMultiprocessor(&per_cu, (const void*)mega_fwd, 512, LDS_BYTES);
        if (per_cu < 1) { fprintf(stderr, "kernel_launch: occupancy query says %d blocks per CU\n", per_cu); per_cu = 1; }
        if (per_cu > 1) per_cu = 1;
        grid = cus * per_cu;
        (void)hipGetLastError();
    }
    if (grid < 0) return;
    if (hipMemsetAsync((char*)d_ws + WS_BAR, 0, BAR_ZERO_BYTES, stream) != hipSuccess) { fprintf(stderr, "kernel_launch: hipMemsetAsync of the barrier words failed\n"); return; }
    Args a{};
    for (int i = 0; i < 31; ++i) a.in[i] = d_in[i];
    a.out = (float*)d_out; a.ws = (unsigned char*)d_ws; a.ph_lo = 0; a.ph_hi = N_PHASES;
    void* kargs[] = {&a};
    hipError_t e = hipLaunchCooperativeKernel((const void*)mega_fwd, dim3(grid), dim3(512), kargs, LDS_BYTES, stream);
    if (e != hipSuccess) fprintf(stderr, "kernel_launch: cooperative launch failed: %s (grid %d)\n", hipGetErrorString(e), grid);
}
```

Baseline: 2.539 ms.

## Replace sumsq atomics with per-tile slots, keep residual in bf16, drop attn K/V prefetch

```diff
diff --git a/kernel.hip b/kernel.hip
--- a/kernel.hip
+++ b/kernel.hip
@@ -174,7 +174,8 @@
 constexpr size_t WS_U = WS_OV, WS_CQ = WS_OV + 32 * MiB, WS_CKV = WS_OV + 44 * MiB, WS_KPE = WS_OV + 52 * MiB, WS_Q1 = WS_OV + 53 * MiB, WS_K1 = WS_OV + 77 * MiB, WS_VT1 = WS_OV + 101 * MiB,
                  WS_ST = WS_OV + 117 * MiB, WS_G = WS_OV + 121 * MiB, WS_MIX = WS_OV + 137 * MiB;
 constexpr size_t WS_Q2 = WS_OV, WS_K2 = WS_OV + 32 * MiB, WS_VT2 = WS_OV + 64 * MiB, WS_OA = WS_OV + 96 * MiB, WS_O1S = WS_OV + 128 * MiB;
-constexpr size_t WS_END = 289 * MiB;
+constexpr size_t WS_SSL = 289 * MiB;
+constexpr size_t WS_END = 297 * MiB;
 constexpr int LDS_BYTES = 135168;
 
 __constant__ float INV_M[16] = {1.000000000e+00f, 5.623413252e-01f, 3.162277660e-01f, 1.778279410e-01f, 1.000000000e-01f, 5.623413252e-02f, 3.162277660e-02f, 1.778279410e-02f,
@@ -192,6 +193,10 @@
 __device__ __forceinline__ float sigmoidf_(float v) { return __builtin_amdgcn_rcpf(1.f + __builtin_amdgcn_exp2f(-v * LOG2E)); }
 typedef __attribute__((address_space(1))) void* gvoidp;
 __device__ __forceinline__ gvoidp ldptr(const LAS unsigned long long* tab, int i) { const unsigned long long v = tab[i]; const unsigned lo = __builtin_amdgcn_readfirstlane((unsigned)v), hi = __builtin_amdgcn_readfirstlane((unsigned)(v >> 32)); return (gvoidp)(((unsigned long long)hi << 32) | lo); }
+template <int N4> __device__ __forceinline__ float ss_sum(const float* slots, int row) { const f32x4* p = (const f32x4*)(slots + (size_t)row * 16); float t = 0.f;
+#pragma unroll
+    for (int i = 0; i < N4; ++i) { const f32x4 v = p[i]; t += (v[0] + v[1]) + (v[2] + v[3]); }
+    return t; }
 __device__ __forceinline__ int swap23(int s) { return (s & ~12) | ((s & 4) << 1) | ((s & 8) >> 1); }
 
 struct EpiSwiglu { static constexpr bool PERM = true, AFTER_DRAIN = false;
@@ -201,7 +206,7 @@
 #pragma unroll
         for (int ai = 0; ai < 2; ++ai)
 #pragma unroll
-            for (int m = 0; m < 4; ++m) { int row = row0 + ai * 128 + m * 16; asm volatile("" : "+v"(row) :: "memory"); const float rs = __builtin_amdgcn_rsqf(ss[row] * (1.f / D_) + EPS);
+            for (int m = 0; m < 4; ++m) { int row = row0 + ai * 128 + m * 16; asm volatile("" : "+v"(row) :: "memory"); const float rs = __builtin_amdgcn_rsqf(ss_sum<4>(ss, row) * (1.f / D_) + EPS);
                 float a[8];
 #pragma unroll
                 for (int n = 0; n < 2; ++n)
@@ -212,7 +217,7 @@
     }
 };
 struct EpiResid { static constexpr bool PERM = true, AFTER_DRAIN = false;
-    const float* Xin; float* Xout; bf16_t* XB; float* ssout; float sc;
+    const float* Xin32; const bf16_t* XinB; float* Xout32; bf16_t* XB; float* ssout; float sc;
     __device__ __forceinline__ void operator()(const f32x4 (&acc)[2][2][4][2], const Unit& u, int wr, int wc, int fr, int fq) const {
         const int row0 = u.pm * 256 + wr * 64 + fr, col0 = u.pn * 256 + wc * 32 + 8 * fq;
 #pragma unroll
@@ -221,12 +226,15 @@
             for (int m = 0; m < 4; ++m) { int row = row0 + ai * 128 + m * 16; asm volatile("" : "+v"(row) :: "memory"); float sq = 0.f;
 #pragma unroll
                 for (int bj = 0; bj < 2; ++bj) { const size_t off = (size_t)row * D_ + col0 + bj * 128;
-                    f32x4 x0 = *(const f32x4*)(Xin + off), x1 = *(const f32x4*)(Xin + off + 4);
+                    f32x4 x0, x1;
+                    if (Xin32) { x0 = *(const f32x4*)(Xin32 + off); x1 = *(const f32x4*)(Xin32 + off + 4); }
+                    else { const u32x4 xw = *(const u32x4*)(XinB + off); x0 = (f32x4){bf2f(xw[0] & 0xffffu), bf2f(xw[0] >> 16), bf2f(xw[1] & 0xffffu), bf2f(xw[1] >> 16)};
+                           x1 = (f32x4){bf2f(xw[2] & 0xffffu), bf2f(xw[2] >> 16), bf2f(xw[3] & 0xffffu), bf2f(xw[3] >> 16)}; }
                     x0 = x0 + acc[ai][bj][m][0] * sc; x1 = x1 + acc[ai][bj][m][1] * sc;
-                    *(f32x4*)(Xout + off) = x0; *(f32x4*)(Xout + off + 4) = x1;
+                    if (Xout32) { *(f32x4*)(Xout32 + off) = x0; *(f32x4*)(Xout32 + off + 4) = x1; }
                     if (XB) { u32x4 w = {pk2(x0[0], x0[1]), pk2(x0[2], x0[3]), pk2(x1[0], x1[1]), pk2(x1[2], x1[3])}; *(u32x4*)(XB + off) = w; }
                     sq += (x0[0] * x0[0] + x0[1] * x0[1]) + (x0[2] * x0[2] + x0[3] * x0[3]) + (x1[0] * x1[0] + x1[1] * x1[1]) + (x1[2] * x1[2] + x1[3] * x1[3]); }
-                if (ssout) { sq += __shfl_xor(sq, 16); sq += __shfl_xor(sq, 32); if (fq == 0) atomicAdd(ssout + row, sq); } }
+                if (ssout) { sq += __shfl_xor(sq, 16); sq += __shfl_xor(sq, 32); if (fq == 0) ssout[(size_t)row * 16 + u.pn * 4 + wc] = sq; } }
     }
 };
 __device__ __forceinline__ void rope8(float (&v)[8], f32x4 c4, f32x4 s4) {
@@ -240,7 +248,7 @@
 #pragma unroll
         for (int ai = 0; ai < 2; ++ai)
 #pragma unroll
-            for (int m = 0; m < 4; ++m) { int row = row0 + ai * 128 + m * 16; asm volatile("" : "+v"(row) :: "memory"); const float rs = __builtin_amdgcn_rsqf(ss[row] * (1.f / D_) + EPS);
+            for (int m = 0; m < 4; ++m) { int row = row0 + ai * 128 + m * 16; asm volatile("" : "+v"(row) :: "memory"); const float rs = __builtin_amdgcn_rsqf(ss_sum<4>(ss, row) * (1.f / D_) + EPS);
                 float sq = 0.f, skv = 0.f;
 #pragma unroll
                 for (int bj = 0; bj < 2; ++bj) { const int col = u.pn * 256 + bj * 128 + wc * 32 + 8 * fq;
@@ -259,8 +267,8 @@
                     else if (col >= 1024) { u32x4 w = {pk2(v[0], v[1]), pk2(v[2], v[3]), pk2(v[4], v[5]), pk2(v[6], v[7])}; *(u32x4*)(CKV + (size_t)row * 256 + (col - 1024)) = w;
 #pragma unroll
                         for (int i = 0; i < 8; ++i) skv += v[i] * v[i]; } }
-                if (u.pn == 2 || u.pn == 3) { sq += __shfl_xor(sq, 16); sq += __shfl_xor(sq, 32); if (fq == 0) atomicAdd(ssq + row, sq); }
-                if (u.pn == 4) { skv += __shfl_xor(skv, 16); skv += __shfl_xor(skv, 32); if (fq == 0) atomicAdd(sskv + row, skv); } }
+                if (u.pn == 2 || u.pn == 3) { sq += __shfl_xor(sq, 16); sq += __shfl_xor(sq, 32); if (fq == 0) ssq[(size_t)row * 16 + (u.pn - 2) * 4 + wc] = sq; }
+                if (u.pn == 4) { skv += __shfl_xor(skv, 16); skv += __shfl_xor(skv, 32); if (fq == 0) sskv[(size_t)row * 16 + wc] = skv; } }
     }
 };
 struct EpiQ { static constexpr bool PERM = true, AFTER_DRAIN = false;
@@ -270,7 +278,7 @@
 #pragma unroll
         for (int ai = 0; ai < 2; ++ai)
 #pragma unroll
-            for (int m = 0; m < 4; ++m) { int row = row0 + ai * 128 + m * 16; asm volatile("" : "+v"(row) :: "memory"); const float rs = __builtin_amdgcn_rsqf(ssq[row] * (1.f / 384.f) + EPS) * QSCALE1;
+            for (int m = 0; m < 4; ++m) { int row = row0 + ai * 128 + m * 16; asm volatile("" : "+v"(row) :: "memory"); const float rs = __builtin_amdgcn_rsqf(ss_sum<2>(ssq, row) * (1.f / 384.f) + EPS) * QSCALE1;
                 const int b = row >> 13, s = row & (S_ - 1);
 #pragma unroll
                 for (int bj = 0; bj < 2; ++bj) { const int col = u.pn * 256 + bj * 128 + wc * 32 + 8 * fq, h = col / 96, j = col - h * 96;
@@ -291,7 +299,7 @@
 #pragma unroll
         for (int ai = 0; ai < 2; ++ai)
 #pragma unroll
-            for (int m = 0; m < 4; ++m) { int row = row0 + ai * 128 + m * 16; asm volatile("" : "+v"(row) :: "memory"); const float rs = __builtin_amdgcn_rsqf(sskv[row] * (1.f / 256.f) + EPS);
+            for (int m = 0; m < 4; ++m) { int row = row0 + ai * 128 + m * 16; asm volatile("" : "+v"(row) :: "memory"); const float rs = __builtin_amdgcn_rsqf(ss_sum<1>(sskv, row) * (1.f / 256.f) + EPS);
                 const int b = row >> 13, s = row & (S_ - 1);
 #pragma unroll
                 for (int bj = 0; bj < 2; ++bj) { const int col = u.pn * 256 + bj * 128 + wc * 32 + 8 * fq, h = col >> 7, j = col & 127;
@@ -336,7 +344,7 @@
 #pragma unroll
         for (int ai = 0; ai < 2; ++ai)
 #pragma unroll
-            for (int m = 0; m < 4; ++m) { int row = row0 + ai * 128 + m * 16; asm volatile("" : "+v"(row) :: "memory"); float rs = __builtin_amdgcn_rsqf(ss[row] * (1.f / D_) + EPS); if (sec == 0) rs *= QSCALE2;
+            for (int m = 0; m < 4; ++m) { int row = row0 + ai * 128 + m * 16; asm volatile("" : "+v"(row) :: "memory"); float rs = __builtin_amdgcn_rsqf(ss_sum<4>(ss, row) * (1.f / D_) + EPS); if (sec == 0) rs *= QSCALE2;
                 const int b = row >> 13, s = row & (S_ - 1);
 #pragma unroll
                 for (int bj = 0; bj < 2; ++bj) { const int cc = (u.pn & 3) * 256 + bj * 128 + wc * 32 + 8 * fq, h = cc >> 7, wi = cc & 127;
@@ -435,40 +443,27 @@
 template <int DK, int DV>
 __device__ __forceinline__ void attn_fused(f32x16& n0, f32x16& n1, const f32x16& p0, const f32x16& p1, f32x16 (&o)[DV / 32], float mhat, float& lrun, const LAS unsigned char* kb, const LAS unsigned char* vb,
                                            const bf16x8 (&qf)[DK / 16], const f32x16& negm, int q, int hi) {
-    constexpr int KP = DK * 2 + 16, VP = 144, NKS = DK / 16, NB = DV / 32;
-    constexpr int KMAX = (NKS + 3) / 4;
-    constexpr bool PFV = DV <= 64;
+    constexpr int KP = DK * 2 + 16, VP = 144, NKS = DK / 16;
     n0 = negm; n1 = negm;
     float ls = 0.f;
-    bf16x8 kc0[KMAX], kc1[KMAX], vc[NB], kn0[KMAX], kn1[KMAX], vn[NB];
-#define ATT_RD_SLICE(j, k0a, k1a, va) do { _Pragma("unroll") for (int i_ = 0; i_ < KMAX; ++i_) { const int ks_ = ((j) * NKS) / 4 + i_; if (ks_ < (((j) + 1) * NKS) / 4) { \
-            if (PFV) { k0a[i_] = *(const LAS bf16x8*)(kb + q * KP + ks_ * 32 + hi * 16); k1a[i_] = *(const LAS bf16x8*)(kb + (32 + q) * KP + ks_ * 32 + hi * 16); } } } \
-        if (PFV) { _Pragma("unroll") for (int blk_ = 0; blk_ < NB; ++blk_) va[blk_] = *(const LAS bf16x8*)(vb + (32 * blk_ + q) * VP + (16 * (j) + 8 * hi) * 2); } } while (0)
-    ATT_RD_SLICE(0, kc0, kc1, vc);
 #pragma unroll
     for (int j = 0; j < 4; ++j) {
-        if (j < 3) ATT_RD_SLICE(j + 1, kn0, kn1, vn);
-#pragma unroll
-        for (int i = 0; i < KMAX; ++i) { const int ks = (j * NKS) / 4 + i; if (ks < ((j + 1) * NKS) / 4) {
-            const bf16x8 ka_ = PFV ? kc0[i] : *(const LAS bf16x8*)(kb + q * KP + ks * 32 + hi * 16), kb_ = PFV ? kc1[i] : *(const LAS bf16x8*)(kb + (32 + q) * KP + ks * 32 + hi * 16);
-            n0 = __builtin_amdgcn_mfma_f32_32x32x16_bf16(ka_, qf[ks], n0, 0, 0, 0);
-            n1 = __builtin_amdgcn_mfma_f32_32x32x16_bf16(kb_, qf[ks], n1, 0, 0, 0); } }
+#pragma unroll
+        for (int ks = (j * NKS) / 4; ks < ((j + 1) * NKS) / 4; ++ks) {
+            const bf16x8 k0 = *(const LAS bf16x8*)(kb + q * KP + ks * 32 + hi * 16);
+            const bf16x8 k1 = *(const LAS bf16x8*)(kb + (32 + q) * KP + ks * 32 + hi * 16);
+            n0 = __builtin_amdgcn_mfma_f32_32x32x16_bf16(k0, qf[ks], n0, 0, 0, 0);
+            n1 = __builtin_amdgcn_mfma_f32_32x32x16_bf16(k1, qf[ks], n1, 0, 0, 0); }
         float e[8];
 #pragma unroll
         for (int i = 0; i < 8; ++i) { const float sv = (j < 2) ? p0[8 * (j & 1) + i] : p1[8 * (j & 1) + i]; e[i] = __builtin_amdgcn_exp2f(sv); }
         ls += ((e[0] + e[1]) + (e[2] + e[3])) + ((e[4] + e[5]) + (e[6] + e[7]));
         u32x4 pa = {pk2(e[0], e[1]), pk2(e[2], e[3]), pk2(e[4], e[5]), pk2(e[6], e[7])}; const bf16x8 pw = __builtin_bit_cast(bf16x8, pa);
 #pragma unroll
-        for (int blk = 0; blk < NB; ++blk) { const bf16x8 va_ = PFV ? vc[blk] : *(const LAS bf16x8*)(vb + (32 * blk + q) * VP + (16 * j + 8 * hi) * 2);
-            o[blk] = __builtin_amdgcn_mfma_f32_32x32x16_bf16(va_, pw, o[blk], 0, 0, 0); }
+        for (int blk = 0; blk < DV / 32; ++blk) { const bf16x8 a = *(const LAS bf16x8*)(vb + (32 * blk + q) * VP + (16 * j + 8 * hi) * 2);
+            o[blk] = __builtin_amdgcn_mfma_f32_32x32x16_bf16(a, pw, o[blk], 0, 0, 0); }
         __builtin_amdgcn_sched_barrier(0);
-        if (j < 3) {
-#pragma unroll
-            for (int i = 0; i < KMAX; ++i) if (PFV) { kc0[i] = kn0[i]; kc1[i] = kn1[i]; }
-#pragma unroll
-            for (int blk = 0; blk < NB; ++blk) if (PFV) vc[blk] = vn[blk]; }
-    }
-#undef ATT_RD_SLICE
+    }
     lrun += ls;
 }
 template <int DK, int DV>
@@ -784,7 +779,7 @@
 #define od_w_out ((const float*)LDP_(29))
 #define final_norm ((const float*)LDP_(30))
 #define OUT ((float*)LDP_(31))
-#define SS ((float*)(ws + (WS_SS)))
+#define SS ((float*)(ws + (WS_SSL)))
 #define AB ((f32x2*)(ws + (WS_S5P)))
 #define ABL ((f32x2*)(ws + (WS_S5P + 2048 * 8)))
 #define BB ((f32x2*)(ws + (WS_S5P + 4096 * 8)))
@@ -823,7 +818,6 @@
         int Gv = G; asm volatile("" : "+s"(Gv)); const int NGW = Gv * 8, NGT = Gv * 512;
         const bool ffn_a = (ph == 1 || ph == 8 || ph == 10 || ph == 15), ffn_b = (ph == 2 || ph == 9 || ph == 11 || ph == 16);
         if (EN(0) && ph == 0) { for (int rep0_ = 0; rep0_ < REP_P0; ++rep0_) { TIDVARS;
-            for (int i = gt; i < 7 * T_; i += NGT) SS[T_ + i] = 0.f;
             LAS float* scr = (LAS float*)(lds + w * 8448);
             constexpr int I_GU = 16 * 176, I_D = 44 * 32, I_EVIN = 16 * 40, I_UQ = 6 * 24, I_UKV = 4 * 32, I_GLU = 8 * 16, I_SQ = 16 * 32, I_ODIN = 16 * 96;
             constexpr int NITEMS = 4 * I_GU + 4 * I_D + I_EVIN + I_UQ + I_UKV + I_GLU + I_SQ + I_ODIN + I_SQ;
@@ -845,7 +839,7 @@
 #pragma unroll
                 for (int j = 0; j < 4; ++j) { const f32x4 v = xr[64 * j]; s += (v[0] * v[0] + v[1] * v[1]) + (v[2] * v[2] + v[3] * v[3]);
                     u32x2 o = {pk2(v[0], v[1]), pk2(v[2], v[3])}; *(u32x2*)(XB + (size_t)m * D_ + (64 * j + lane) * 4) = o; }
-                s = wave_sum(s); if (lane == 0) SS[m] = s; }
+                s = wave_sum(s); if (lane < 16) SS[(size_t)m * 16 + lane] = (lane == 0) ? s : 0.f; }
             for (int e = gt; e < T_ * 24; e += NGT) { const bool mm = e < T_ * 16; const int e2 = mm ? e : e - T_ * 16; const int t = mm ? (e2 >> 4) : (e2 >> 3), i = mm ? (e2 & 15) : (e2 & 7);
                 const double ang = (double)positions[t] * (double)(mm ? INV_M[i] : INV_T[i]); const double kk = __builtin_rint(ang * 0.15915494309189535);
                 const float r = (float)(ang - kk * 6.283185307179586);
@@ -859,28 +853,28 @@
         } } else if (EN(1) && ffn_a) {
             const int idx = (ph == 1) ? 0 : (ph == 8) ? 1 : (ph == 10) ? 2 : 3; const int si = (ph == 1) ? 0 : (ph == 8) ? 2 : (ph == 10) ? 3 : 5;
             pg8::Gemm g{XB, WGU + (size_t)idx * 2 * FF_ * D_, T_, 2 * FF_, D_, D_, D_}; pg8::StaticOrder S; S.init(T_, 2 * FF_, G, bx);
-            EpiSwiglu E{ACT, SS + si * T_};
+            EpiSwiglu E{ACT, SS + (size_t)si * T_ * 16};
             for (int rep_ = 0; rep_ < REP_FFNA; ++rep_) { pg8::gemm_phase<EpiSwiglu, pg8::StaticOrder, true, true>(lds, g, S, E); __syncthreads(); }
         } else if (EN(2) && ffn_b) {
             const int idx = (ph == 2) ? 0 : (ph == 9) ? 1 : (ph == 11) ? 2 : 3; const int so = (ph == 2) ? 1 : (ph == 9) ? 3 : (ph == 11) ? 4 : -1;
             pg8::Gemm g{ACT, WD + (size_t)idx * D_ * FF_, T_, D_, FF_, FF_, FF_}; pg8::StaticOrder S; S.init(T_, D_, G, bx);
-            EpiResid E{ph == 2 ? x_in : OUT, OUT, so >= 0 ? XB : nullptr, so >= 0 ? SS + so * T_ : nullptr, 0.5f};
+            EpiResid E{ph == 2 ? x_in : nullptr, XB, so >= 0 ? nullptr : OUT, so >= 0 ? XB : nullptr, so >= 0 ? SS + (size_t)so * T_ * 16 : nullptr, 0.5f};
             pg8::gemm_phase<EpiResid, pg8::StaticOrder, true, true>(lds, g, S, E);
         } else if (EN(7) && (ph == 7 || ph == 14)) {
             pg8::Gemm g{ph == 7 ? MIX : OA, ph == 7 ? WEVOUT : WODOUT, T_, D_, D_, D_, D_}; pg8::StaticOrder S; S.init(T_, D_, G, bx);
-            EpiResid E{OUT, OUT, XB, SS + (ph == 7 ? 2 : 5) * T_, 1.0f};
+            EpiResid E{nullptr, XB, nullptr, XB, SS + (size_t)(ph == 7 ? 2 : 5) * T_ * 16, 1.0f};
             pg8::gemm_phase<EpiResid, pg8::StaticOrder, true, true>(lds, g, S, E);
         } else if (EN(3) && ph == 3) {
             pg8::Gemm g{XB, WEVIN, T_, 1280, D_, D_, D_}; pg8::StaticOrder S; S.init(T_, 1280, G, bx);
-            EpiEvIn E{SS + 1 * T_, U, CQ, CKV, KPE, SS + 6 * T_, SS + 7 * T_, COSM, SINM};
+            EpiEvIn E{SS + (size_t)1 * T_ * 16, U, CQ, CKV, KPE, SS + (size_t)6 * T_ * 16, SS + (size_t)7 * T_ * 16, COSM, SINM};
             pg8::gemm_phase<EpiEvIn, pg8::StaticOrder, true, true>(lds, g, S, E);
         } else if (EN(4) && ph == 4) {
             if (EN(18)) { pg8::Gemm g{CQ, WUQ, T_, 768, 384, 384, 384}; pg8::StaticOrder S; S.init(T_, 768, G, bx);
-              EpiQ E{SS + 6 * T_, Q1, COSM, SINM};
+              EpiQ E{SS + (size_t)6 * T_ * 16, Q1, COSM, SINM};
               pg8::gemm_phase<EpiQ, pg8::StaticOrder, true, true>(lds, g, S, E); }
             __syncthreads();
             if (EN(19)) { pg8::Gemm g{CKV, WUKV, T_, 1024, 256, 256, 256}; pg8::StaticOrder S; S.init(T_, 1024, G, bx);
-              EpiKV E{SS + 7 * T_, K1, VT1, KPE};
+              EpiKV E{SS + (size_t)7 * T_ * 16, K1, VT1, KPE};
               pg8::gemm_phase<EpiKV, pg8::StaticOrder, true, true>(lds, g, S, E); }
             __syncthreads();
             if (EN(20)) for (int rep_ = 0; rep_ < REP_S5A; ++rep_) { TIDVARS; s5_pass<false>(lds, U, AB, ABL, BB, ST, s5_cre, s5_cim, s5_d, GB, gw, NGW, w, lane); }
@@ -903,7 +897,7 @@
             pg8::gemm_phase<EpiGlu, pg8::StaticOrder, true, true>(lds, g, S, E);
         } else if (EN(12) && ph == 12) {
             pg8::Gemm g{XB, WODIN, T_, 3072, D_, D_, D_}; pg8::StaticOrder S; S.init(T_, 3072, G, bx);
-            EpiOdIn E{SS + 4 * T_, Q2, K2, VT2, COST, SINT};
+            EpiOdIn E{SS + (size_t)4 * T_ * 16, Q2, K2, VT2, COST, SINT};
             pg8::gemm_phase<EpiOdIn, pg8::StaticOrder, true, true>(lds, g, S, E);
         } else if (EN(13) && ph == 13) {
             float lam;
```

Result: faster. 2.454 ms (-3.3%).
